# Performance work log

Measured on AMD Instinct MI355X. Metric: run time of the kernel, lower is better.

## Reference

```python
"""Hybrid bidirectional encoder trunk: 2 layers, shared weights, two request groups.

Layer 0 (even): parallel head groups of a bidirectional RG-LRU (Griffin recurrent block)
and a LongNet-style dilated sliding-window attention with ALiBi, sharing one combined
input projection and one output projection. Layer 1 (odd): multi-head latent attention
(DeepSeek-V3 style, decoupled rotary key). Each layer is followed by a SwiGLU FFN.
Pre-RMSNorm, plain residual adds, final RMSNorm.

Inputs : x_prompt (BATCH, SEQ, D_MODEL), x_sample (DEC_BATCH, DEC_SEQ, D_MODEL), weights.
Outputs: (y_prompt (BATCH, SEQ, D_MODEL), y_sample (DEC_BATCH, DEC_SEQ, D_MODEL)).
"""
import math
import jax, jax.numpy as jnp
from jax import lax

D_MODEL = 1024
BATCH = 4
SEQ = 8192
DEPTH = 2
DEC_BATCH = 4
DEC_SEQ = 4096

EPS = 1e-6
RG_WIDTH = D_MODEL // 2
RG_BLOCKS = 8
RG_BLOCK_DIM = RG_WIDTH // RG_BLOCKS
RG_CONV_W = 4
RG_C = 8.0
DA_HEADS = 8
DA_HEAD_DIM = 64
DA_WIDTH = DA_HEADS * DA_HEAD_DIM
DILATED_PATTERNS = ((128, 1), (512, 4), (2048, 16))
DA_HALF_STEPS = 64
DA_BLOCK = 64
AB_IN_COLS = 2 * RG_WIDTH + 3 * DA_WIDTH
MLA_HEADS = 16
MLA_Q_RANK = 384
MLA_KV_RANK = 256
MLA_NOPE = 64
MLA_ROPE = 32
MLA_V = 64
MLA_QK = MLA_NOPE + MLA_ROPE
MLA_IN_COLS = MLA_Q_RANK + MLA_KV_RANK + MLA_ROPE
MLA_Q_BLOCK = 128
ROPE_THETA = 10000.0
FFN_HIDDEN = int(math.ceil(8 * D_MODEL / 3 / 256) * 256)
NEG_BIG = -1e30
N_AB = (DEPTH + 1) // 2
N_C = DEPTH // 2


def _rmsnorm(x, g):
    xf = x.astype(jnp.float32)
    y = xf * lax.rsqrt(jnp.mean(xf * xf, axis=-1, keepdims=True) + EPS)
    return (y * g.astype(jnp.float32)).astype(x.dtype)


def _swiglu(h, w_gate, w_up, w_down):
    return (jax.nn.silu(h @ w_gate) * (h @ w_up)) @ w_down


def _depthwise_conv(x, w):
    C = x.shape[-1]
    return lax.conv_general_dilated(
        x, w[:, None, :], window_strides=(1,), padding=[(2, 1)],
        dimension_numbers=("NWC", "WIO", "NWC"), feature_group_count=C)


def _lin_combine(c1, c2):
    a1, b1 = c1
    a2, b2 = c2
    return a1 * a2, a2 * b1 + b2


def _rglru_direction(x, w_a, b_a, w_i, b_i, lam, reverse):
    B, S, C = x.shape
    xb = x.reshape(B, S, RG_BLOCKS, RG_BLOCK_DIM)
    r = jax.nn.sigmoid(jnp.einsum("bshi,hij->bshj", xb, w_a).reshape(B, S, C) + b_a)
    gi = jax.nn.sigmoid(jnp.einsum("bshi,hij->bshj", xb, w_i).reshape(B, S, C) + b_i)
    log_a = -RG_C * r * jax.nn.softplus(-lam.astype(jnp.float32))
    a = jnp.exp(log_a)
    u = jnp.sqrt(-jnp.expm1(2.0 * log_a)) * (gi * x)
    _, h = lax.associative_scan(_lin_combine, (a, u), reverse=reverse, axis=1)
    return h


def _dilated_branch(q, k, v, dil, slopes):
    """Banded attention within residue classes t mod dil.
    q,k,v (B,S,H,Dh). Keys at distances dil*j, |j| <= DA_HALF_STEPS.
    Returns o (B,S,H,Dh) float32 and lse (B,S,H) float32."""
    B, S, H, Dh = q.shape
    L = S // dil
    nb = -(-L // DA_BLOCK)
    Lp = nb * DA_BLOCK

    def to_res(t):
        return t.reshape(B, L, dil, H, Dh).transpose(0, 2, 1, 3, 4)

    qr = jnp.pad(to_res(q), ((0, 0), (0, 0), (0, Lp - L), (0, 0), (0, 0)))
    qr = qr.reshape(B, dil, nb, DA_BLOCK, H, Dh)

    def windows(t):
        tp = jnp.pad(to_res(t), ((0, 0), (0, 0), (DA_BLOCK, Lp - L + DA_BLOCK), (0, 0), (0, 0)))
        tp = tp.reshape(B, dil, nb + 2, DA_BLOCK, H, Dh)
        return jnp.concatenate([tp[:, :, :-2], tp[:, :, 1:-1], tp[:, :, 2:]], axis=3)

    kw = windows(k)
    vw = windows(v)
    s = jnp.einsum("bdnqhc,bdnkhc->bdnhqk", qr, kw,
                   preferred_element_type=jnp.float32) * (1.0 / math.sqrt(Dh))
    qi = jnp.arange(nb)[:, None] * DA_BLOCK + jnp.arange(DA_BLOCK)[None, :]
    kj = jnp.arange(nb)[:, None] * DA_BLOCK - DA_BLOCK + jnp.arange(3 * DA_BLOCK)[None, :]
    rel = kj[:, None, :] - qi[:, :, None]
    valid = (jnp.abs(rel) <= DA_HALF_STEPS) & (kj[:, None, :] >= 0) & (kj[:, None, :] < L)
    dist = (dil * jnp.abs(rel)).astype(jnp.float32)
    bias = -slopes[None, :, None, None] * dist[:, None, :, :]
    s = jnp.where(valid[:, None, :, :], s + bias, NEG_BIG)
    lse = jax.nn.logsumexp(s, axis=-1)
    p = jnp.exp(s - lse[..., None])
    o = jnp.einsum("bdnhqk,bdnkhc->bdnqhc", p, vw.astype(jnp.float32))
    o = o.reshape(B, dil, Lp, H, Dh)[:, :, :L].transpose(0, 2, 1, 3, 4).reshape(B, S, H, Dh)
    lse = lse.transpose(0, 1, 2, 4, 3).reshape(B, dil, Lp, H)[:, :, :L]
    lse = lse.transpose(0, 2, 1, 3).reshape(B, S, H)
    return o, lse


def _alibi_slopes(n):
    return jnp.asarray([2.0 ** (-8.0 * (h + 1) / n) for h in range(n)], dtype=jnp.float32)


def _mixer_ab(h, w_in, conv_w, conv_b, w_a, b_a, w_i, b_i, lam, w_out):
    B, S, _ = h.shape
    proj = h @ w_in
    xr, gate, q, k, v = jnp.split(proj, 5, axis=-1)
    xr = (_depthwise_conv(xr, conv_w) + conv_b).astype(jnp.float32)
    hr = (_rglru_direction(xr, w_a[0], b_a[0], w_i[0], b_i[0], lam[0], False)
          + _rglru_direction(xr, w_a[1], b_a[1], w_i[1], b_i[1], lam[1], True))
    y_rnn = jax.nn.gelu(gate.astype(jnp.float32)) * hr
    q = q.reshape(B, S, DA_HEADS, DA_HEAD_DIM)
    k = k.reshape(B, S, DA_HEADS, DA_HEAD_DIM)
    v = v.reshape(B, S, DA_HEADS, DA_HEAD_DIM)
    slopes = _alibi_slopes(DA_HEADS)
    outs, lses = [], []
    for _, dil in DILATED_PATTERNS:
        o_g, lse_g = _dilated_branch(q, k, v, dil, slopes)
        outs.append(o_g)
        lses.append(lse_g)
    wgt = jax.nn.softmax(jnp.stack(lses, axis=0), axis=0)
    o = jnp.sum(wgt[..., None] * jnp.stack(outs, axis=0), axis=0)
    y = jnp.concatenate([y_rnn, o.reshape(B, S, DA_WIDTH)], axis=-1).astype(h.dtype)
    return y @ w_out


def _rope_tables(S):
    inv_freq = 1.0 / (ROPE_THETA ** (jnp.arange(0, MLA_ROPE, 2, dtype=jnp.float32) / MLA_ROPE))
    ang = jnp.arange(S, dtype=jnp.float32)[:, None] * inv_freq[None, :]
    return jnp.cos(ang), jnp.sin(ang)


def _rope(t, cos, sin):
    t = t.astype(jnp.float32)
    t1, t2 = jnp.split(t, 2, axis=-1)
    c = cos[None, :, None, :]
    s = sin[None, :, None, :]
    return jnp.concatenate([t1 * c - t2 * s, t1 * s + t2 * c], axis=-1)


def _mixer_mla(h, w_in, q_norm, w_qb, kv_norm, w_kvb, w_out, cos, sin):
    B, S, _ = h.shape
    proj = h @ w_in
    cq = proj[..., :MLA_Q_RANK]
    ckv = proj[..., MLA_Q_RANK:MLA_Q_RANK + MLA_KV_RANK]
    k_rope = proj[..., MLA_Q_RANK + MLA_KV_RANK:]
    qh = (_rmsnorm(cq, q_norm) @ w_qb).reshape(B, S, MLA_HEADS, MLA_QK)
    kvh = (_rmsnorm(ckv, kv_norm) @ w_kvb).reshape(B, S, MLA_HEADS, MLA_NOPE + MLA_V)
    q = jnp.concatenate([qh[..., :MLA_NOPE].astype(jnp.float32),
                         _rope(qh[..., MLA_NOPE:], cos, sin)], axis=-1)
    kr = _rope(k_rope[:, :, None, :], cos, sin)
    k = jnp.concatenate([kvh[..., :MLA_NOPE].astype(jnp.float32),
                         jnp.broadcast_to(kr, (B, S, MLA_HEADS, MLA_ROPE))], axis=-1)
    v = kvh[..., MLA_NOPE:].astype(jnp.float32)
    scale = 1.0 / math.sqrt(MLA_QK)
    nq = S // MLA_Q_BLOCK
    qb = q.reshape(B, nq, MLA_Q_BLOCK, MLA_HEADS, MLA_QK).transpose(1, 0, 2, 3, 4)

    def attend(qblk):
        s = jnp.einsum("bqhc,bkhc->bhqk", qblk, k) * scale
        p = jax.nn.softmax(s, axis=-1)
        return jnp.einsum("bhqk,bkhc->bqhc", p, v)

    o = lax.map(attend, qb)
    o = o.transpose(1, 0, 2, 3, 4).reshape(B, S, MLA_HEADS * MLA_V).astype(h.dtype)
    return o @ w_out


def _trunk(x, norm_mix, norm_ffn, norm_final,
           ab_w_in, ab_conv_w, ab_conv_b, rg_w_a, rg_b_a, rg_w_i, rg_b_i, rg_lam, ab_w_out,
           mla_w_in, mla_q_norm, mla_w_qb, mla_kv_norm, mla_w_kvb, mla_w_out,
           ffn_w_gate, ffn_w_up, ffn_w_down):
    S = x.shape[1]
    cos, sin = _rope_tables(S)
    for layer in range(DEPTH):
        h = _rmsnorm(x, norm_mix[layer])
        j = layer // 2
        if layer % 2 == 0:
            y = _mixer_ab(h, ab_w_in[j], ab_conv_w[j], ab_conv_b[j], rg_w_a[j], rg_b_a[j],
                          rg_w_i[j], rg_b_i[j], rg_lam[j], ab_w_out[j])
        else:
            y = _mixer_mla(h, mla_w_in[j], mla_q_norm[j], mla_w_qb[j], mla_kv_norm[j],
                           mla_w_kvb[j], mla_w_out[j], cos, sin)
        x = x + y
        h = _rmsnorm(x, norm_ffn[layer])
        x = x + _swiglu(h, ffn_w_gate[layer], ffn_w_up[layer], ffn_w_down[layer])
    return _rmsnorm(x, norm_final)


def setup_inputs(seed: int = 0) -> dict:
    key = jax.random.key(seed)
    ks = jax.random.split(key, 32)
    f32 = jnp.float32

    def w(k, shape, fan_in, gain=1.0):
        return jax.random.normal(k, shape, f32) * (gain * fan_in ** -0.5)

    def gain(k, shape):
        return 1.0 + 0.02 * jax.random.normal(k, shape, f32)

    def bias(k, shape):
        return 0.02 * jax.random.normal(k, shape, f32)

    a0 = jax.random.uniform(ks[12], (N_AB, 2, RG_WIDTH), f32, 0.9, 0.999)
    return {
        "x_prompt": jax.random.normal(ks[0], (BATCH, SEQ, D_MODEL), f32),
        "x_sample": jax.random.normal(ks[1], (DEC_BATCH, DEC_SEQ, D_MODEL), f32),
        "norm_mix": gain(ks[2], (DEPTH, D_MODEL)),
        "norm_ffn": gain(ks[3], (DEPTH, D_MODEL)),
        "norm_final": gain(ks[4], (D_MODEL,)),
        "ab_w_in": w(ks[5], (N_AB, D_MODEL, AB_IN_COLS), D_MODEL),
        "ab_conv_w": w(ks[6], (N_AB, RG_CONV_W, RG_WIDTH), RG_CONV_W),
        "ab_conv_b": bias(ks[7], (N_AB, RG_WIDTH)),
        "rg_w_a": w(ks[8], (N_AB, 2, RG_BLOCKS, RG_BLOCK_DIM, RG_BLOCK_DIM), RG_BLOCK_DIM),
        "rg_b_a": bias(ks[9], (N_AB, 2, RG_WIDTH)),
        "rg_w_i": w(ks[10], (N_AB, 2, RG_BLOCKS, RG_BLOCK_DIM, RG_BLOCK_DIM), RG_BLOCK_DIM),
        "rg_b_i": bias(ks[11], (N_AB, 2, RG_WIDTH)),
        "rg_lam": jnp.log(a0) - jnp.log1p(-a0),
        "ab_w_out": w(ks[13], (N_AB, RG_WIDTH + DA_WIDTH, D_MODEL), RG_WIDTH + DA_WIDTH, 0.5),
        "mla_w_in": w(ks[14], (N_C, D_MODEL, MLA_IN_COLS), D_MODEL),
        "mla_q_norm": gain(ks[15], (N_C, MLA_Q_RANK)),
        "mla_w_qb": w(ks[16], (N_C, MLA_Q_RANK, MLA_HEADS * MLA_QK), MLA_Q_RANK),
        "mla_kv_norm": gain(ks[17], (N_C, MLA_KV_RANK)),
        "mla_w_kvb": w(ks[18], (N_C, MLA_KV_RANK, MLA_HEADS * (MLA_NOPE + MLA_V)), MLA_KV_RANK),
        "mla_w_out": w(ks[19], (N_C, MLA_HEADS * MLA_V, D_MODEL), MLA_HEADS * MLA_V, 0.5),
        "ffn_w_gate": w(ks[20], (DEPTH, D_MODEL, FFN_HIDDEN), D_MODEL),
        "ffn_w_up": w(ks[21], (DEPTH, D_MODEL, FFN_HIDDEN), D_MODEL),
        "ffn_w_down": w(ks[22], (DEPTH, FFN_HIDDEN, D_MODEL), FFN_HIDDEN, 0.5),
    }


def reference(x_prompt, x_sample, norm_mix, norm_ffn, norm_final,
              ab_w_in, ab_conv_w, ab_conv_b, rg_w_a, rg_b_a, rg_w_i, rg_b_i, rg_lam, ab_w_out,
              mla_w_in, mla_q_norm, mla_w_qb, mla_kv_norm, mla_w_kvb, mla_w_out,
              ffn_w_gate, ffn_w_up, ffn_w_down):
    params = (norm_mix, norm_ffn, norm_final,
              ab_w_in, ab_conv_w, ab_conv_b, rg_w_a, rg_b_a, rg_w_i, rg_b_i, rg_lam, ab_w_out,
              mla_w_in, mla_q_norm, mla_w_qb, mla_kv_norm, mla_w_kvb, mla_w_out,
              ffn_w_gate, ffn_w_up, ffn_w_down)
    y_prompt = _trunk(x_prompt, *params)
    y_sample = _trunk(x_sample, *params)
    return (y_prompt, y_sample)
```

## Files before the change

kernel.hip:

```cpp
#include <hip/hip_runtime.h>
#include <hip/hip_cooperative_groups.h>
#include <cstdint>
#include <cstdio>
namespace cg = cooperative_groups;

#ifndef SINGLE_LAUNCH
#define SINGLE_LAUNCH 1
#endif

typedef unsigned short u16;
typedef short bf16x8 __attribute__((ext_vector_type(8)));
typedef short s16x4 __attribute__((ext_vector_type(4)));
typedef float f32x16 __attribute__((ext_vector_type(16)));
typedef float f32x4 __attribute__((ext_vector_type(4)));
typedef float f32x2 __attribute__((ext_vector_type(2)));
typedef unsigned u32x4 __attribute__((ext_vector_type(4)));
typedef unsigned u32x2 __attribute__((ext_vector_type(2)));
typedef __bf16 bf2_t __attribute__((ext_vector_type(2)));
#define DI __device__ __forceinline__
#define MFMA32(a, b, c) __builtin_amdgcn_mfma_f32_32x32x16_bf16((a), (b), (c), 0, 0, 0)

constexpr int M_TOT = 49152, M_P = 32768, DM = 1024, FH = 2816;
constexpr float LOG2E = 1.4426950408889634f;
constexpr size_t MiB = 1ull << 20;
constexpr size_t WT_ABIN = 0;
constexpr size_t WT_ABOUT = WT_ABIN + 2560ull * 1024 * 2;
constexpr size_t WT_GU0 = WT_ABOUT + 1024ull * 1024 * 2;
constexpr size_t WT_DOWN0 = WT_GU0 + 5632ull * 1024 * 2;
constexpr size_t WT_MLAIN = WT_DOWN0 + 1024ull * 2816 * 2;
constexpr size_t WT_QB = WT_MLAIN + 768ull * 1024 * 2;
constexpr size_t WT_KVB = WT_QB + 1536ull * 384 * 2;
constexpr size_t WT_MLAOUT = WT_KVB + 2048ull * 256 * 2;
constexpr size_t WT_GU1 = WT_MLAOUT + 1024ull * 1024 * 2;
constexpr size_t WT_DOWN1 = WT_GU1 + 5632ull * 1024 * 2;
constexpr size_t WT_GATES = WT_DOWN1 + 1024ull * 2816 * 2;
constexpr size_t WT_END = WT_GATES + 32ull * 4096 * 2;
static_assert(WT_END <= 46 * MiB, "weights region");
constexpr size_t OFF_SUM = 46 * MiB;
constexpr size_t OFF_KR = 46 * MiB;
constexpr size_t OFF_COS = 52 * MiB;
constexpr size_t OFF_SIN = 52 * MiB + 512 * 1024;
constexpr size_t OFF_H = 54 * MiB;
constexpr size_t OFF_CQN = 54 * MiB;
constexpr size_t OFF_CKVN = 90 * MiB;
constexpr size_t OFF_O = 54 * MiB;
constexpr size_t OFF_PROJ = 150 * MiB;
constexpr size_t OFF_ACT = 150 * MiB;
constexpr size_t OFF_P2 = 150 * MiB;
constexpr size_t OFF_Q = 150 * MiB;
constexpr size_t OFF_KV = 294 * MiB;
constexpr size_t OFF_Y = 390 * MiB;
constexpr size_t OFF_CARRY = 486 * MiB;
constexpr size_t OFF_BAR = 489 * MiB;
constexpr size_t WS_NEED = 490 * MiB;

struct Params {
  const float* xin0; const float* xin1;
  const float* norm_mix; const float* norm_ffn; const float* norm_final;
  const float* ab_w_in; const float* conv_w; const float* conv_b;
  const float* w_a; const float* b_a; const float* w_i; const float* b_i; const float* lam; const float* ab_w_out;
  const float* mla_w_in; const float* q_norm; const float* w_qb; const float* kv_norm; const float* w_kvb; const float* mla_w_out;
  const float* w_gate; const float* w_up; const float* w_down;
  float* out; char* ws;
};

DI float bf2f(u16 v) { return __uint_as_float(((unsigned)v) << 16); }
DI float bfs2f(short v) { return __uint_as_float(((unsigned)(u16)v) << 16); }
DI unsigned pk2(float lo, float hi) { f32x2 v = {lo, hi}; bf2_t r = __builtin_convertvector(v, bf2_t); return __builtin_bit_cast(unsigned, r); }
DI u16 f2bf(float a) { return (u16)(pk2(a, 0.f) & 0xffffu); }
DI int crow(int r, int hi) { return (r & 3) + 8 * (r >> 2) + 4 * hi; }
DI float sigmoidf_(float x) { return 1.f / (1.f + __expf(-x)); }
DI float pl32_max(float v) { auto rr = __builtin_amdgcn_permlane32_swap(__float_as_uint(v), __float_as_uint(v), false, false); return fmaxf(__uint_as_float(rr[0]), __uint_as_float(rr[1])); }
DI float pl32_sum(float v) { auto rr = __builtin_amdgcn_permlane32_swap(__float_as_uint(v), __float_as_uint(v), false, false); return __uint_as_float(rr[0]) + __uint_as_float(rr[1]); }
DI s16x4 tr_read(unsigned addr) { s16x4 r; asm volatile("ds_read_b64_tr_b16 %0, %1" : "=&v"(r) : "v"(addr) : "memory"); return r; }
#define LGKM0() do { asm volatile("s_waitcnt lgkmcnt(0)" ::: "memory"); __builtin_amdgcn_sched_barrier(0); } while (0)
DI bf16x8 cat4(s16x4 l, s16x4 h) { return (bf16x8){l[0], l[1], l[2], l[3], h[0], h[1], h[2], h[3]}; }
DI bf16x8 pack8(const f32x16& x, int s) {
  u32x4 w = {pk2(x[8 * s + 0], x[8 * s + 1]), pk2(x[8 * s + 2], x[8 * s + 3]), pk2(x[8 * s + 4], x[8 * s + 5]), pk2(x[8 * s + 6], x[8 * s + 7])};
  return __builtin_bit_cast(bf16x8, w);
}
DI void row_info(int m, int& seq_lo, int& S) { if (m < M_P) { seq_lo = m & ~8191; S = 8192; } else { seq_lo = M_P + ((m - M_P) & ~4095); S = 4096; } }

DI void tr_job(const float* __restrict__ src, int K, int N, u16* __restrict__ dst, int mode, float* tile, int bid, int nb, int& rot) {
  const int tk = K >> 6, tn = (N + 63) >> 6, nt = tk * tn;
  const int tx = threadIdx.x & 63, ty = threadIdx.x >> 6;
  for (int t = (bid + nb - rot) % nb; t < nt; t += nb) {
    const int k0 = (t / tn) << 6, n0 = (t % tn) << 6;
    __syncthreads();
#pragma unroll 4
    for (int r = 0; r < 16; ++r) { const int kk = ty + 4 * r, n = n0 + tx; tile[kk * 65 + tx] = n < N ? src[(size_t)(k0 + kk) * N + n] : 0.f; }
    __syncthreads();
#pragma unroll 4
    for (int r = 0; r < 16; ++r) {
      const int nn = ty + 4 * r, n = n0 + nn;
      if (n < N) { const int row = mode == 0 ? n : ((n >> 5) * 64 + (n & 31) + (mode == 2 ? 32 : 0)); dst[(size_t)row * K + k0 + tx] = f2bf(tile[tx * 65 + nn]); }
    }
  }
  rot = (rot + nt) % nb;
}

DI void rmsnorm_phase(const float* __restrict__ s0, const float* __restrict__ s1, const float* __restrict__ g, u16* outb, float* outf, int gw, int nw) {
  const int lane = threadIdx.x & 63;
  for (int m = gw; m < M_TOT; m += nw) {
    const float* src = m < M_P ? s0 + (size_t)m * DM : s1 + (size_t)(m - M_P) * DM;
    f32x4 v[4];
#pragma unroll
    for (int i = 0; i < 4; ++i) v[i] = *(const f32x4*)(src + i * 256 + lane * 4);
    float ss = 0.f;
#pragma unroll
    for (int i = 0; i < 4; ++i) ss += v[i][0] * v[i][0] + v[i][1] * v[i][1] + v[i][2] * v[i][2] + v[i][3] * v[i][3];
#pragma unroll
    for (int o = 32; o > 0; o >>= 1) ss += __shfl_xor(ss, o);
    const float rs = rsqrtf(ss * (1.f / 1024.f) + 1e-6f);
#pragma unroll
    for (int i = 0; i < 4; ++i) {
      const f32x4 gg = *(const f32x4*)(g + i * 256 + lane * 4);
      const f32x4 y = v[i] * rs * gg;
      if (outb) { u32x2 w = {pk2(y[0], y[1]), pk2(y[2], y[3])}; *(u32x2*)(outb + (size_t)m * DM + i * 256 + lane * 4) = w; }
      else *(f32x4*)(outf + (size_t)m * DM + i * 256 + lane * 4) = y;
    }
  }
}

DI void prep_phase(const Params& p, char* lds, int bid, int nb) {
  float* tile = (float*)lds;
  char* ws = p.ws;
  int rot = 0;
  tr_job(p.ab_w_in, 1024, 2560, (u16*)(ws + WT_ABIN), 0, tile, bid, nb, rot);
  tr_job(p.ab_w_out, 1024, 1024, (u16*)(ws + WT_ABOUT), 0, tile, bid, nb, rot);
  tr_job(p.w_gate, 1024, FH, (u16*)(ws + WT_GU0), 1, tile, bid, nb, rot);
  tr_job(p.w_up, 1024, FH, (u16*)(ws + WT_GU0), 2, tile, bid, nb, rot);
  tr_job(p.w_gate + (size_t)1024 * FH, 1024, FH, (u16*)(ws + WT_GU1), 1, tile, bid, nb, rot);
  tr_job(p.w_up + (size_t)1024 * FH, 1024, FH, (u16*)(ws + WT_GU1), 2, tile, bid, nb, rot);
  tr_job(p.w_down, FH, 1024, (u16*)(ws + WT_DOWN0), 0, tile, bid, nb, rot);
  tr_job(p.w_down + (size_t)FH * 1024, FH, 1024, (u16*)(ws + WT_DOWN1), 0, tile, bid, nb, rot);
  tr_job(p.mla_w_in, 1024, 672, (u16*)(ws + WT_MLAIN), 0, tile, bid, nb, rot);
  tr_job(p.w_qb, 384, 1536, (u16*)(ws + WT_QB), 0, tile, bid, nb, rot);
  tr_job(p.w_kvb, 256, 2048, (u16*)(ws + WT_KVB), 0, tile, bid, nb, rot);
  tr_job(p.mla_w_out, 1024, 1024, (u16*)(ws + WT_MLAOUT), 0, tile, bid, nb, rot);
  for (int dg = 0; dg < 32; ++dg) {
    const int cb = dg & 7, gate = (dg >> 3) & 1, dir = dg >> 4;
    const float* src = (gate == 0 ? p.w_a : p.w_i) + (size_t)(dir * 8 + cb) * 4096;
    tr_job(src, 64, 64, (u16*)(ws + WT_GATES) + (size_t)dg * 4096, 0, tile, bid, nb, rot);
  }
  const int gtid = bid * 256 + threadIdx.x, gn = nb * 256;
  { u16* d = (u16*)(ws + WT_MLAIN) + (size_t)672 * 1024; for (int i = gtid; i < 96 * 1024; i += gn) d[i] = 0; }
  { float* ct = (float*)(ws + OFF_COS); float* st = (float*)(ws + OFF_SIN);
    for (int i = gtid; i < 8192 * 16; i += gn) {
      const int pos = i >> 4, k = i & 15;
      const float inv_freq = 1.0f / powf(10000.0f, (float)(2 * k) / 32.0f);
      const float ang = (float)pos * inv_freq;
      double f = (double)ang * 0.15915494309189535; f -= rint(f);
      ct[i] = __builtin_amdgcn_cosf((float)f); st[i] = __builtin_amdgcn_sinf((float)f);
    } }
  rmsnorm_phase(p.xin0, p.xin1, p.norm_mix, (u16*)(ws + OFF_H), nullptr, bid * 4 + (threadIdx.x >> 6), nb * 4);
}

constexpr int GP = 72;
enum { EPI_BF16 = 0, EPI_RESID = 1, EPI_SWIGLU = 2 };
template <int EPI>
DI void gemm_phase(const u16* __restrict__ A, int lda, const u16* __restrict__ Bt, int K, int N, u16* outb, int ldo,
                   const float* r0, const float* r1, float* outf, char* lds, int bid, int nb) {
  const int tid = threadIdx.x, lane = tid & 63, wid = tid >> 6, wr = wid >> 1, wc = wid & 1, r32 = lane & 31, hi = lane >> 5;
  u16* As = (u16*)lds; u16* Bs = As + 2 * 128 * GP;
  const int nN = N >> 7, nT = (M_TOT >> 7) * nN, nk = K >> 6;
  const int lrow = tid >> 3, lch = tid & 7;
  const bool swz = (nb == 512);
  const int GN = (nN & 3) == 0 ? 4 : 2, GM = 64 / GN, nSN = nN / GN, nST = ((M_TOT >> 7) / GM) * nSN;
  const int xcd = bid & 7, jb = bid >> 3;
  const int nIter = swz ? (nST - xcd + 7) / 8 : (nT - bid + nb - 1) / nb;
  for (int it = 0; it < nIter; ++it) {
    int tm, tn;
    if (swz) { const int st = xcd + 8 * it, sm = st / nSN, sn = st - sm * nSN; tm = sm * GM + jb / GN; tn = sn * GN + (jb % GN); }
    else { const int t = bid + it * nb; tm = t / nN; tn = t - tm * nN; }
    const u16* Ag = A + (size_t)(tm * 128 + lrow) * lda + lch * 8;
    const u16* Bg = Bt + (size_t)(tn * 128 + lrow) * K + lch * 8;
    f32x16 acc00 = {}, acc01 = {}, acc10 = {}, acc11 = {};
    u32x4 ra0[4], rb0[4], ra1[4], rb1[4];
#define G_LOAD(RA, RB, KT) do { _Pragma("unroll") for (int i = 0; i < 4; ++i) { RA[i] = *(const u32x4*)(Ag + (size_t)i * 32 * lda + (KT) * 64); RB[i] = *(const u32x4*)(Bg + (size_t)i * 32 * K + (KT) * 64); } } while (0)
#define G_STORE(RA, RB, BUF) do { u16* ad = As + (BUF) * 128 * GP; u16* bd = Bs + (BUF) * 128 * GP; _Pragma("unroll") for (int i = 0; i < 4; ++i) { *(u32x4*)(ad + (lrow + 32 * i) * GP + lch * 8) = RA[i]; *(u32x4*)(bd + (lrow + 32 * i) * GP + lch * 8) = RB[i]; } } while (0)
#define G_COMPUTE(BUF) do { const u16* as = As + (BUF) * 128 * GP + (wr * 64 + r32) * GP + hi * 8; const u16* bs = Bs + (BUF) * 128 * GP + (wc * 64 + r32) * GP + hi * 8; \
      _Pragma("unroll") for (int ks = 0; ks < 4; ++ks) { \
        const bf16x8 a0 = *(const bf16x8*)(as + ks * 16), a1 = *(const bf16x8*)(as + 32 * GP + ks * 16); \
        const bf16x8 b0 = *(const bf16x8*)(bs + ks * 16), b1 = *(const bf16x8*)(bs + 32 * GP + ks * 16); \
        acc00 = MFMA32(a0, b0, acc00); acc01 = MFMA32(a0, b1, acc01); acc10 = MFMA32(a1, b0, acc10); acc11 = MFMA32(a1, b1, acc11); } } while (0)
    G_LOAD(ra0, rb0, 0);
    G_LOAD(ra1, rb1, 1);
    G_STORE(ra0, rb0, 0);
    __syncthreads();
    for (int kt = 0; kt < nk; kt += 2) {
      if (kt + 2 < nk) G_LOAD(ra0, rb0, kt + 2);
      G_COMPUTE(0);
      G_STORE(ra1, rb1, 1);
      __syncthreads();
      if (kt + 3 < nk) G_LOAD(ra1, rb1, kt + 3);
      G_COMPUTE(1);
      if (kt + 2 < nk) G_STORE(ra0, rb0, 0);
      __syncthreads();
    }
#undef G_LOAD
#undef G_STORE
#undef G_COMPUTE
    const int mrow = tm * 128 + wr * 64;
    if constexpr (EPI == EPI_BF16) {
      const int col = tn * 128 + wc * 64 + r32;
#pragma unroll
      for (int reg = 0; reg < 16; ++reg) {
        const int rr = crow(reg, hi);
        u16* o0 = outb + (size_t)(mrow + rr) * ldo + col; u16* o1 = outb + (size_t)(mrow + 32 + rr) * ldo + col;
        o0[0] = f2bf(acc00[reg]); o0[32] = f2bf(acc01[reg]); o1[0] = f2bf(acc10[reg]); o1[32] = f2bf(acc11[reg]);
      }
    } else if constexpr (EPI == EPI_RESID) {
      const int col = tn * 128 + wc * 64 + r32;
      const float* rb_ = (tm * 128 < M_P) ? r0 : (r1 - (size_t)M_P * DM);
#pragma unroll
      for (int reg = 0; reg < 16; ++reg) {
        const int rr = crow(reg, hi);
        const size_t i0 = (size_t)(mrow + rr) * DM + col, i1 = (size_t)(mrow + 32 + rr) * DM + col;
        const float x00 = rb_[i0], x01 = rb_[i0 + 32], x10 = rb_[i1], x11 = rb_[i1 + 32];
        outf[i0] = x00 + acc00[reg]; outf[i0 + 32] = x01 + acc01[reg]; outf[i1] = x10 + acc10[reg]; outf[i1 + 32] = x11 + acc11[reg];
      }
    } else {
      const int col = (tn * 2 + wc) * 32 + r32;
#pragma unroll
      for (int reg = 0; reg < 16; ++reg) {
        const int rr = crow(reg, hi);
        const float g0 = acc00[reg], u0 = acc01[reg], g1 = acc10[reg], u1 = acc11[reg];
        outb[(size_t)(mrow + rr) * ldo + col] = f2bf(g0 * sigmoidf_(g0) * u0);
        outb[(size_t)(mrow + 32 + rr) * ldo + col] = f2bf(g1 * sigmoidf_(g1) * u1);
      }
    }
  }
}

template <bool FINAL>
DI void rg_phase(const Params& p, char* lds, int bid, int nb) {
  const int tid = threadIdx.x, lane = tid & 63, wid = tid >> 6, r32 = lane & 31, hi = lane >> 5;
  float* xcf = (float*)lds;
  u16* xcb = (u16*)(lds + 16384);
  float* Ab = (float*)(lds + 25600);
  float* U0 = (float*)(lds + 41984);
  float* U1 = (float*)(lds + 58368);
  const u16* PROJ = (const u16*)(p.ws + OFF_PROJ);
  const u16* WG = (const u16*)(p.ws + WT_GATES);
  float* SUM = (float*)(p.ws + OFF_SUM);
  const float* CARRY = (const float*)(p.ws + OFF_CARRY);
  u16* Y = (u16*)(p.ws + OFF_Y);
  for (int it = bid; it < 768 * 8; it += nb) {
    const int gc = it >> 3, cb = it & 7, m0 = gc * 64;
    int seq_lo, S; row_info(m0, seq_lo, S); const int seq_hi = seq_lo + S;
    __syncthreads();
    {
      const int ch = tid & 63, tq = tid >> 6, c = cb * 64 + ch;
      const float w0 = p.conv_w[c], w1 = p.conv_w[512 + c], w2 = p.conv_w[1024 + c], w3 = p.conv_w[1536 + c], cbias = p.conv_b[c];
      const int t0 = tq * 16;
      auto ld = [&](int t) -> float { const int m = m0 + t; return (m >= seq_lo && m < seq_hi) ? bf2f(PROJ[(size_t)m * 2560 + c]) : 0.f; };
      float xm2 = ld(t0 - 2), xm1 = ld(t0 - 1), x0 = ld(t0);
#pragma unroll 4
      for (int t = t0; t < t0 + 16; ++t) {
        const float xp1 = ld(t + 1);
        const float xc = w0 * xm2 + w1 * xm1 + w2 * x0 + w3 * xp1 + cbias;
        xcf[t * 64 + ch] = xc; xcb[t * 72 + ch] = f2bf(xc);
        xm2 = xm1; xm1 = x0; x0 = xp1;
      }
    }
    __syncthreads();
#pragma unroll 1
    for (int dir = 0; dir < 2; ++dir) {
      float* Ub = dir == 0 ? U0 : U1;
      {
        const int mt = wid >> 1, nt = wid & 1;
        f32x16 aa = {}, ai = {};
        const u16* wa = WG + (size_t)((dir * 2 + 0) * 8 + cb) * 4096 + (nt * 32 + r32) * 64 + 8 * hi;
        const u16* wi = WG + (size_t)((dir * 2 + 1) * 8 + cb) * 4096 + (nt * 32 + r32) * 64 + 8 * hi;
#pragma unroll
        for (int ks = 0; ks < 4; ++ks) {
          const bf16x8 af = *(const bf16x8*)(xcb + (mt * 32 + r32) * 72 + ks * 16 + 8 * hi);
          const bf16x8 ba = *(const bf16x8*)(wa + ks * 16), bi = *(const bf16x8*)(wi + ks * 16);
          aa = MFMA32(af, ba, aa); ai = MFMA32(af, bi, ai);
        }
        const int ch = nt * 32 + r32, c = cb * 64 + ch;
        const float bav = p.b_a[dir * 512 + c], biv = p.b_i[dir * 512 + c];
        const float sp = log1pf(__expf(-p.lam[dir * 512 + c]));
#pragma unroll
        for (int reg = 0; reg < 16; ++reg) {
          const int tok = mt * 32 + crow(reg, hi);
          const float r = sigmoidf_(aa[reg] + bav), gi = sigmoidf_(ai[reg] + biv);
          const float la = -8.f * r * sp, a = __expf(la);
          const float mult = sqrtf(fmaxf(0.f, 1.f - __expf(2.f * la)));
          Ab[tok * 64 + ch] = a; Ub[tok * 64 + ch] = mult * gi * xcf[tok * 64 + ch];
        }
      }
      __syncthreads();
      if (tid < 64) {
        const int ch = tid, c = cb * 64 + ch;
        if (!FINAL) {
          float h = 0.f, P = 1.f;
#pragma unroll 8
          for (int k = 0; k < 64; ++k) { const int t = dir == 0 ? k : 63 - k; const float a = Ab[t * 64 + ch], u = Ub[t * 64 + ch]; h = a * h + u; P *= a; }
          SUM[(size_t)((gc * 2 + dir) * 2 + 0) * 512 + c] = P; SUM[(size_t)((gc * 2 + dir) * 2 + 1) * 512 + c] = h;
        } else {
          float h = CARRY[(size_t)(gc * 2 + dir) * 512 + c];
          if (dir == 0) {
#pragma unroll 8
            for (int t = 0; t < 64; ++t) { const float a = Ab[t * 64 + ch], u = Ub[t * 64 + ch]; h = a * h + u; Ub[t * 64 + ch] = h; }
          } else {
#pragma unroll 8
            for (int k = 0; k < 64; ++k) {
              const int t = 63 - k; const float a = Ab[t * 64 + ch], u = Ub[t * 64 + ch]; h = a * h + u;
              const float gt = bf2f(PROJ[(size_t)(m0 + t) * 2560 + 512 + c]);
              const float ge = gt * sigmoidf_(1.5957691216057308f * (gt + 0.044715f * gt * gt * gt));
              Y[(size_t)(m0 + t) * 1024 + c] = f2bf(ge * (U0[t * 64 + ch] + h));
            }
          }
        }
      }
      __syncthreads();
    }
  }
}

DI void rg_carry_phase(const Params& p, int bid, int nb) {
  const float* __restrict__ SUM = (const float*)(p.ws + OFF_SUM);
  float* __restrict__ CARRY = (float*)(p.ws + OFF_CARRY);
  for (int idx = bid * 256 + threadIdx.x; idx < 8192; idx += nb * 256) {
    const int c = idx & 511, dir = (idx >> 9) & 1, seq = idx >> 10;
    const int gc0 = seq < 4 ? seq * 128 : 512 + (seq - 4) * 64, nch = seq < 4 ? 128 : 64;
    float carry = 0.f;
    for (int k0 = 0; k0 < nch; k0 += 8) {
      float P[8], Hh[8];
#pragma unroll
      for (int j = 0; j < 8; ++j) { const int k = k0 + j, gc = dir == 0 ? gc0 + k : gc0 + nch - 1 - k; P[j] = SUM[(size_t)((gc * 2 + dir) * 2 + 0) * 512 + c]; Hh[j] = SUM[(size_t)((gc * 2 + dir) * 2 + 1) * 512 + c]; }
#pragma unroll
      for (int j = 0; j < 8; ++j) { const int k = k0 + j, gc = dir == 0 ? gc0 + k : gc0 + nch - 1 - k; CARRY[(size_t)(gc * 2 + dir) * 512 + c] = carry; carry = P[j] * carry + Hh[j]; }
    }
  }
}

DI void dil_tile_info(int ti, int m0, int& d, int& u0) {
  if (ti < 5) { d = 16; u0 = m0 - 1024 + ti * 512; } else if (ti < 13) { d = 4; u0 = m0 - 256 + (ti - 5) * 128; } else { d = 1; u0 = m0 - 64 + (ti - 13) * 32; }
}
DI void dilated_phase(const Params& p, char* lds, int gw, int nw) {
  const int lane = threadIdx.x & 63, wid = threadIdx.x >> 6, r32 = lane & 31, hi = lane >> 5;
  u16* Vl = (u16*)(lds + wid * 6144);
  const unsigned vbase = (unsigned)(uintptr_t)Vl;
  const int li = lane & 15, tq = li >> 2, tp = li & 3, g1 = (lane >> 4) & 1;
  const unsigned trb = vbase + (4 * hi + tq) * 192 + (16 * g1 + 4 * tp) * 2;
  const u16* PROJ = (const u16*)(p.ws + OFF_PROJ);
  u16* Y = (u16*)(p.ws + OFF_Y);
  const int vrow = lane >> 3, vch = lane & 7;
  for (int id = gw; id < 12288; id += nw) {
    const int res = id & 15, h = (id >> 4) & 7, sp = id >> 7;
    const int m0 = sp * 512 + res;
    int seq_lo, S; row_info(sp * 512, seq_lo, S); const int seq_hi = seq_lo + S;
    const int mq = m0 + 16 * r32;
    bf16x8 qf[4];
#pragma unroll
    for (int ks = 0; ks < 4; ++ks) qf[ks] = *(const bf16x8*)(PROJ + (size_t)mq * 2560 + 1024 + h * 64 + ks * 16 + 8 * hi);
    const float slope2 = exp2f(-(float)(h + 1)) * LOG2E;
    const float c1 = 0.125f * LOG2E;
    float m_run = -1e30f, l_run = 0.f; f32x16 o0 = {}, o1 = {};
    const u16* kbase = PROJ + 1536 + h * 64 + 8 * hi;
    const u16* vbaseg = PROJ + 2048 + h * 64 + vch * 8;
    bf16x8 kf[4]; u32x4 vr[4];
    { int d, u0; dil_tile_info(0, m0, d, u0);
      const int ur = min(max(u0 + d * r32, seq_lo), seq_hi - 1);
#pragma unroll
      for (int ks = 0; ks < 4; ++ks) kf[ks] = *(const bf16x8*)(kbase + (size_t)ur * 2560 + ks * 16);
#pragma unroll
      for (int i = 0; i < 4; ++i) { const int uv = min(max(u0 + d * (vrow + 8 * i), seq_lo), seq_hi - 1); vr[i] = *(const u32x4*)(vbaseg + (size_t)uv * 2560); } }
#pragma unroll 1
    for (int ti = 0; ti < 33; ++ti) {
      int d, u0; dil_tile_info(ti, m0, d, u0);
#pragma unroll
      for (int i = 0; i < 4; ++i) *(u32x4*)(Vl + (vrow + 8 * i) * 96 + vch * 8) = vr[i];
      f32x16 pt = {};
#pragma unroll
      for (int ks = 0; ks < 4; ++ks) pt = MFMA32(kf[ks], qf[ks], pt);
      if (ti + 1 < 33) {
        int dn, un; dil_tile_info(ti + 1, m0, dn, un);
        const int ur = min(max(un + dn * r32, seq_lo), seq_hi - 1);
#pragma unroll
        for (int ks = 0; ks < 4; ++ks) kf[ks] = *(const bf16x8*)(kbase + (size_t)ur * 2560 + ks * 16);
#pragma unroll
        for (int i = 0; i < 4; ++i) { const int uv = min(max(un + dn * (vrow + 8 * i), seq_lo), seq_hi - 1); vr[i] = *(const u32x4*)(vbaseg + (size_t)uv * 2560); }
      }
      const s16x4 l00 = tr_read(trb), h00 = tr_read(trb + 8 * 192), l01 = tr_read(trb + 64), h01 = tr_read(trb + 8 * 192 + 64);
      const s16x4 l10 = tr_read(trb + 16 * 192), h10 = tr_read(trb + 24 * 192), l11 = tr_read(trb + 16 * 192 + 64), h11 = tr_read(trb + 24 * 192 + 64);
      const int du0 = u0 - mq + d * 4 * hi, lim = 64 * d;
      float pmax = -INFINITY;
#pragma unroll
      for (int reg = 0; reg < 16; ++reg) {
        const int du = du0 + d * ((reg & 3) + 8 * (reg >> 2)), u = mq + du, ad = du < 0 ? -du : du;
        const bool valid = (ad <= lim) && (u >= seq_lo) && (u < seq_hi);
        const float tv = valid ? (pt[reg] * c1 - slope2 * (float)ad) : -INFINITY;
        pt[reg] = tv; pmax = fmaxf(pmax, tv);
      }
      pmax = pl32_max(pmax);
      if (__any(pmax > m_run)) {
        const float mn = fmaxf(m_run, pmax), alpha = __builtin_amdgcn_exp2f(m_run - mn);
        m_run = mn; l_run *= alpha;
#pragma unroll
        for (int reg = 0; reg < 16; ++reg) { o0[reg] *= alpha; o1[reg] *= alpha; }
      }
      float ps = 0.f;
#pragma unroll
      for (int reg = 0; reg < 16; ++reg) { pt[reg] = __builtin_amdgcn_exp2f(pt[reg] - m_run); ps += pt[reg]; }
      ps = pl32_sum(ps);
      l_run += ps;
      const bf16x8 pb0 = pack8(pt, 0), pb1 = pack8(pt, 1);
      LGKM0();
      o0 = MFMA32(cat4(l00, h00), pb0, o0); o0 = MFMA32(cat4(l10, h10), pb1, o0);
      o1 = MFMA32(cat4(l01, h01), pb0, o1); o1 = MFMA32(cat4(l11, h11), pb1, o1);
    }
    const float inv = 1.f / l_run;
    u16* yo = Y + (size_t)mq * 1024 + 512 + h * 64 + 4 * hi;
#pragma unroll
    for (int g = 0; g < 4; ++g) {
      u32x2 w0 = {pk2(o0[4 * g] * inv, o0[4 * g + 1] * inv), pk2(o0[4 * g + 2] * inv, o0[4 * g + 3] * inv)};
      u32x2 w1 = {pk2(o1[4 * g] * inv, o1[4 * g + 1] * inv), pk2(o1[4 * g + 2] * inv, o1[4 * g + 3] * inv)};
      *(u32x2*)(yo + 8 * g) = w0; *(u32x2*)(yo + 32 + 8 * g) = w1;
    }
  }
}

DI void mla_norm_phase(const Params& p, int gw, int nw) {
  const int lane = threadIdx.x & 63;
  const u16* P2 = (const u16*)(p.ws + OFF_P2);
  u16* CQN = (u16*)(p.ws + OFF_CQN); u16* CKVN = (u16*)(p.ws + OFF_CKVN); u16* KR = (u16*)(p.ws + OFF_KR);
  const float* ct = (const float*)(p.ws + OFF_COS); const float* st = (const float*)(p.ws + OFF_SIN);
  for (int m = gw; m < M_TOT; m += nw) {
    const u16* src = P2 + (size_t)m * 768;
    float q[6], kv[4]; float sq = 0.f, skv = 0.f;
#pragma unroll
    for (int i = 0; i < 6; ++i) { q[i] = bf2f(src[i * 64 + lane]); sq += q[i] * q[i]; }
#pragma unroll
    for (int i = 0; i < 4; ++i) { kv[i] = bf2f(src[384 + i * 64 + lane]); skv += kv[i] * kv[i]; }
#pragma unroll
    for (int o = 32; o > 0; o >>= 1) { sq += __shfl_xor(sq, o); skv += __shfl_xor(skv, o); }
    const float rq = rsqrtf(sq * (1.f / 384.f) + 1e-6f), rkv = rsqrtf(skv * (1.f / 256.f) + 1e-6f);
#pragma unroll
    for (int i = 0; i < 6; ++i) CQN[(size_t)m * 384 + i * 64 + lane] = f2bf(q[i] * rq * p.q_norm[i * 64 + lane]);
#pragma unroll
    for (int i = 0; i < 4; ++i) CKVN[(size_t)m * 256 + i * 64 + lane] = f2bf(kv[i] * rkv * p.kv_norm[i * 64 + lane]);
    if (lane < 16) {
      const int pos = m < M_P ? (m & 8191) : ((m - M_P) & 4095);
      const float t1 = bf2f(src[640 + lane]), t2 = bf2f(src[656 + lane]);
      const float c = ct[pos * 16 + lane], s = st[pos * 16 + lane];
      KR[(size_t)m * 32 + lane] = f2bf(t1 * c - t2 * s); KR[(size_t)m * 32 + 16 + lane] = f2bf(t1 * s + t2 * c);
    }
  }
}

constexpr int KP = 104, VP = 96;
DI void mla_unit(const Params& p, char* lds, int seqbase, int S, int h, int qb) {
  const int tid = threadIdx.x, lane = tid & 63, wid = tid >> 6, r32 = lane & 31, hi = lane >> 5;
  u16* Kl = (u16*)lds;
  u16* Vl = (u16*)(lds + 2 * 64 * KP * 2);
  const unsigned vbase = (unsigned)(uintptr_t)Vl;
  const int li = lane & 15, tq = li >> 2, tp = li & 3, g1 = (lane >> 4) & 1;
  const unsigned trb = vbase + (4 * hi + tq) * (VP * 2) + (16 * g1 + 4 * tp) * 2;
  const u16* Q = (const u16*)(p.ws + OFF_Q); const u16* KV = (const u16*)(p.ws + OFF_KV); const u16* KR = (const u16*)(p.ws + OFF_KR);
  u16* O = (u16*)(p.ws + OFF_O);
  const float* ct = (const float*)(p.ws + OFF_COS); const float* st = (const float*)(p.ws + OFF_SIN);
  const int pos = qb * 128 + wid * 32 + r32, qrow = seqbase + pos;
  bf16x8 qf[6];
#pragma unroll
  for (int d0 = 0; d0 < 6; ++d0) qf[d0] = *(const bf16x8*)(Q + (size_t)qrow * 1536 + h * 96 + d0 * 16 + 8 * hi);
  const float C = 0.10206207261596577f * LOG2E;
#pragma unroll
  for (int j = 0; j < 8; ++j) {
    const float c = ct[pos * 16 + 8 * hi + j], s = st[pos * 16 + 8 * hi + j];
    const float t1 = bfs2f(qf[4][j]), t2 = bfs2f(qf[5][j]);
    qf[4][j] = (short)f2bf((t1 * c - t2 * s) * C); qf[5][j] = (short)f2bf((t1 * s + t2 * c) * C);
  }
#pragma unroll
  for (int d0 = 0; d0 < 4; ++d0)
#pragma unroll
    for (int j = 0; j < 8; ++j) qf[d0][j] = (short)f2bf(bfs2f(qf[d0][j]) * C);
  const u16* ksrc[3]; int kdst[3];
#pragma unroll
  for (int i = 0; i < 3; ++i) {
    const int idx = tid + 256 * i, row = idx / 12, c = idx - row * 12;
    ksrc[i] = c < 8 ? KV + (size_t)(seqbase + row) * 2048 + h * 128 + c * 8 : KR + (size_t)(seqbase + row) * 32 + (c - 8) * 8;
    kdst[i] = row * KP + c * 8;
  }
  const int kstride[3] = {0, 0, 0}; (void)kstride;
  const int vrow = tid >> 3, vc = tid & 7;
  const u16* vsrc = KV + (size_t)(seqbase + vrow) * 2048 + h * 128 + 64 + vc * 8;
  const int vdst = vrow * VP + vc * 8;
  size_t kadv[3];
#pragma unroll
  for (int i = 0; i < 3; ++i) { const int idx = tid + 256 * i, row = idx / 12, c = idx - row * 12; (void)row; kadv[i] = c < 8 ? (size_t)64 * 2048 : (size_t)64 * 32; }
  float l_run = 0.f; f32x16 o0 = {}, o1 = {}, negm = {};
  const int nkt = S >> 6;
  u32x4 rk[3], rv[2];
#pragma unroll
  for (int i = 0; i < 3; ++i) rk[i] = *(const u32x4*)(ksrc[i]);
  rv[0] = *(const u32x4*)(vsrc); rv[1] = *(const u32x4*)(vsrc + (size_t)32 * 2048);
#pragma unroll
  for (int i = 0; i < 3; ++i) *(u32x4*)(Kl + kdst[i]) = rk[i];
  *(u32x4*)(Vl + vdst) = rv[0]; *(u32x4*)(Vl + vdst + 32 * VP) = rv[1];
  __syncthreads();
#pragma unroll 1
  for (int kt = 0; kt < nkt; ++kt) {
    const int cur = kt & 1;
    if (kt + 1 < nkt) {
#pragma unroll
      for (int i = 0; i < 3; ++i) rk[i] = *(const u32x4*)(ksrc[i] + (size_t)(kt + 1) * kadv[i]);
      rv[0] = *(const u32x4*)(vsrc + (size_t)(kt + 1) * 64 * 2048); rv[1] = *(const u32x4*)(vsrc + (size_t)(kt + 1) * 64 * 2048 + (size_t)32 * 2048);
    }
    const u16* kl = Kl + cur * 64 * KP + r32 * KP + 8 * hi;
    f32x16 p0, p1;
    { const bf16x8 k0 = *(const bf16x8*)(kl), k1 = *(const bf16x8*)(kl + 32 * KP);
      p0 = MFMA32(k0, qf[0], negm); p1 = MFMA32(k1, qf[0], negm); }
#pragma unroll
    for (int d0 = 1; d0 < 6; ++d0) {
      const bf16x8 k0 = *(const bf16x8*)(kl + d0 * 16), k1 = *(const bf16x8*)(kl + 32 * KP + d0 * 16);
      p0 = MFMA32(k0, qf[d0], p0); p1 = MFMA32(k1, qf[d0], p1);
    }
    const unsigned tb = trb + cur * (64 * VP * 2), tc = tb + 64;
    const s16x4 a0 = tr_read(tb), b0 = tr_read(tb + 8 * VP * 2), a1 = tr_read(tb + 16 * VP * 2), b1 = tr_read(tb + 24 * VP * 2);
    const s16x4 a2 = tr_read(tb + 32 * VP * 2), b2 = tr_read(tb + 40 * VP * 2), a3 = tr_read(tb + 48 * VP * 2), b3 = tr_read(tb + 56 * VP * 2);
    const s16x4 c0 = tr_read(tc), d0_ = tr_read(tc + 8 * VP * 2), c1 = tr_read(tc + 16 * VP * 2), d1 = tr_read(tc + 24 * VP * 2);
    const s16x4 c2 = tr_read(tc + 32 * VP * 2), d2 = tr_read(tc + 40 * VP * 2), c3 = tr_read(tc + 48 * VP * 2), d3 = tr_read(tc + 56 * VP * 2);
    float pmax = fmaxf(p0[0], p1[0]);
#pragma unroll
    for (int r = 1; r < 16; ++r) pmax = fmaxf(pmax, fmaxf(p0[r], p1[r]));
    pmax = pl32_max(pmax);
    if (kt == 0 || __any(pmax > 8.f)) {
      const float delta = kt == 0 ? pmax : fmaxf(pmax, 0.f);
      const float alpha = kt == 0 ? 1.f : __builtin_amdgcn_exp2f(-delta);
#pragma unroll
      for (int r = 0; r < 16; ++r) { negm[r] -= delta; p0[r] -= delta; p1[r] -= delta; o0[r] *= alpha; o1[r] *= alpha; }
      l_run *= alpha;
    }
    float ps = 0.f;
#pragma unroll
    for (int r = 0; r < 16; ++r) { p0[r] = __builtin_amdgcn_exp2f(p0[r]); p1[r] = __builtin_amdgcn_exp2f(p1[r]); ps += p0[r] + p1[r]; }
    ps = pl32_sum(ps);
    l_run += ps;
    const bf16x8 pb0 = pack8(p0, 0), pb1 = pack8(p0, 1), pb2 = pack8(p1, 0), pb3 = pack8(p1, 1);
    LGKM0();
    o0 = MFMA32(cat4(a0, b0), pb0, o0); o1 = MFMA32(cat4(c0, d0_), pb0, o1);
    o0 = MFMA32(cat4(a1, b1), pb1, o0); o1 = MFMA32(cat4(c1, d1), pb1, o1);
    o0 = MFMA32(cat4(a2, b2), pb2, o0); o1 = MFMA32(cat4(c2, d2), pb2, o1);
    o0 = MFMA32(cat4(a3, b3), pb3, o0); o1 = MFMA32(cat4(c3, d3), pb3, o1);
    if (kt + 1 < nkt) {
      u16* kd = Kl + (cur ^ 1) * 64 * KP; u16* vd = Vl + (cur ^ 1) * 64 * VP;
#pragma unroll
      for (int i = 0; i < 3; ++i) *(u32x4*)(kd + kdst[i]) = rk[i];
      *(u32x4*)(vd + vdst) = rv[0]; *(u32x4*)(vd + vdst + 32 * VP) = rv[1];
    }
    __syncthreads();
  }
  const float inv = 1.f / l_run;
  u16* oo = O + (size_t)qrow * 1024 + h * 64 + 4 * hi;
#pragma unroll
  for (int g = 0; g < 4; ++g) {
    u32x2 w0 = {pk2(o0[4 * g] * inv, o0[4 * g + 1] * inv), pk2(o0[4 * g + 2] * inv, o0[4 * g + 3] * inv)};
    u32x2 w1 = {pk2(o1[4 * g] * inv, o1[4 * g + 1] * inv), pk2(o1[4 * g + 2] * inv, o1[4 * g + 3] * inv)};
    *(u32x2*)(oo + 8 * g) = w0; *(u32x2*)(oo + 32 + 8 * g) = w1;
  }
}

DI void mla_attn_phase(const Params& p, char* lds, int bid, int nb) {
  if ((nb & 7) == 0) {
    const int xcd = bid & 7, j = bid >> 3, nper = nb >> 3;
    for (int lu = j; lu < 8 * 64; lu += nper) { const int bh = (lu >> 6) * 8 + xcd, qb = lu & 63; mla_unit(p, lds, (bh >> 4) * 8192, 8192, bh & 15, qb); }
    for (int lu = j; lu < 8 * 32; lu += nper) { const int bh = (lu >> 5) * 8 + xcd, qb = lu & 31; mla_unit(p, lds, M_P + (bh >> 4) * 4096, 4096, bh & 15, qb); }
  } else {
    for (int u = bid; u < 4096; u += nb) { const int bh = u >> 6, qb = u & 63; mla_unit(p, lds, (bh >> 4) * 8192, 8192, bh & 15, qb); }
    for (int u = bid; u < 2048; u += nb) { const int bh = u >> 5, qb = u & 31; mla_unit(p, lds, M_P + (bh >> 4) * 4096, 4096, bh & 15, qb); }
  }
}

#define XB_TMO      128
#define XB_XCNT(j)  (256  + 64 * (j))
#define XB_XSUB(j)  (1280 + 64 * (j))
#define XB_XGEN(j)  (2304 + 64 * (j))
#define XB_TOP      3328
#define XB_TOPGEN   3392
#define XCD_BAR_WORDS 3456
#define XB_SPIN_CAP (1u << 20)
#define LAS __attribute__((address_space(3)))
DI unsigned xb_ld(unsigned* p) { return __hip_atomic_load(p, __ATOMIC_RELAXED, __HIP_MEMORY_SCOPE_AGENT); }
DI unsigned xb_add(unsigned* p, unsigned v) { return __hip_atomic_fetch_add(p, v, __ATOMIC_RELAXED, __HIP_MEMORY_SCOPE_AGENT); }
DI unsigned xb_xcc_id() { return (unsigned)__builtin_amdgcn_s_getreg((3 << 11) | 20) & 0xFu; }
#define XB_SPIN(cond, bar) do { unsigned _sp = 0; while (cond) { __builtin_amdgcn_s_sleep(1); \
    if ((++_sp & 255u) == 0u) { if (xb_ld(&(bar)[XB_TMO])) break; if (_sp > XB_SPIN_CAP) { atomicAdd(&(bar)[XB_TMO], 1u); break; } } } } while (0)
struct XcdBarrier { unsigned* bar; unsigned x; volatile LAS unsigned* st; };
DI XcdBarrier xcd_barrier_post(unsigned* bar, volatile LAS unsigned* st) {
  XcdBarrier b; b.bar = bar; b.x = xb_xcc_id(); b.st = st;
  if (threadIdx.x == 0) (void)xb_add(&bar[XB_XCNT(b.x)], 1u);
  return b;
}
DI void xcd_barrier_complete(unsigned* bar, unsigned x, unsigned& nloc, unsigned& nx) {
  const unsigned G = gridDim.x * gridDim.y * gridDim.z;
  unsigned sum, cnt, mine, sp = 0u;
  for (;;) {
    sum = 0u; cnt = 0u; mine = 0u;
#pragma unroll
    for (unsigned j = 0; j < 16; ++j) { const unsigned c = xb_ld(&bar[XB_XCNT(j)]); sum += c; cnt += (c > 0u) ? 1u : 0u; mine = (j == x) ? c : mine; }
    if (sum == G) break;
    __builtin_amdgcn_s_sleep(1);
    if ((++sp & 255u) == 0u) { if (xb_ld(&bar[XB_TMO])) break; if (sp > XB_SPIN_CAP) { atomicAdd(&bar[XB_TMO], 1u); break; } }
  }
  nloc = mine > 0u ? mine : 1u; nx = cnt > 0u ? cnt : 1u;
}
DI void xcd_barrier(const XcdBarrier& b) {
  asm volatile("s_waitcnt vmcnt(0)" ::: "memory");
  __syncthreads();
  if (threadIdx.x == 0) {
    unsigned* bar = b.bar;
    __builtin_amdgcn_s_waitcnt(0);
    unsigned nloc = b.st[0], nx = b.st[1];
    if (nloc == 0u) { xcd_barrier_complete(bar, b.x, nloc, nx); b.st[0] = nloc; b.st[1] = nx; }
    const unsigned old = xb_add(&bar[XB_XSUB(b.x)], 1u);
    const unsigned gen = old / nloc;
    if (old + 1u == (gen + 1u) * nloc) {
      __builtin_amdgcn_fence(__ATOMIC_RELEASE, "agent");
      asm volatile("s_waitcnt vmcnt(0)" ::: "memory");
      const unsigned og = xb_add(&bar[XB_TOP], 1u);
      const unsigned tg = og / nx;
      if (og + 1u == (tg + 1u) * nx) xb_add(&bar[XB_TOPGEN], 1u);
      else XB_SPIN(xb_ld(&bar[XB_TOPGEN]) == tg, bar);
      __builtin_amdgcn_fence(__ATOMIC_ACQUIRE, "agent");
      xb_add(&bar[XB_XGEN(b.x)], 1u);
      asm volatile("s_waitcnt vmcnt(0)" ::: "memory");
    } else {
      XB_SPIN(xb_ld(&bar[XB_XGEN(b.x)]) == gen, bar);
      __builtin_amdgcn_fence(__ATOMIC_ACQUIRE, "agent");
      asm volatile("s_waitcnt vmcnt(0)" ::: "memory");
    }
  }
  __syncthreads();
}

constexpr int N_PHASES = 19;
constexpr int LDS_BYTES = 74752;
__global__ void __launch_bounds__(256, 2) mega(Params p, int ph_lo, int ph_hi) {
  __shared__ __attribute__((aligned(16))) char lds[LDS_BYTES];
  const int bid = blockIdx.x, nb = gridDim.x;
  const int gw = bid * 4 + (threadIdx.x >> 6), nw = nb * 4;
  char* ws = p.ws;
  float* out1 = p.out + (size_t)M_P * DM;
  __shared__ uint4 xb_words;
  if (threadIdx.x == 0) xb_words = make_uint4(0u, 0u, 0u, 0u);
  __syncthreads();
  XcdBarrier xb; xb.bar = (unsigned*)(ws + OFF_BAR); xb.x = 0; xb.st = (volatile LAS unsigned*)&xb_words;
  if (ph_hi - ph_lo > 1) xb = xcd_barrier_post((unsigned*)(ws + OFF_BAR), (volatile LAS unsigned*)&xb_words);
  if (ph_lo < 0) cg::this_grid().sync();
#ifndef DUP_MASK
#define DUP_MASK 0
#endif
#define PHASE(k, ...) do { if (ph_lo <= (k) && (k) < ph_hi) { __VA_ARGS__ if ((DUP_MASK >> (k)) & 1) { xcd_barrier(xb); __VA_ARGS__ } } if (ph_lo <= (k) && (k) + 1 < ph_hi) xcd_barrier(xb); } while (0)
  PHASE(0, prep_phase(p, lds, bid, nb););
  PHASE(1, gemm_phase<EPI_BF16>((const u16*)(ws + OFF_H), 1024, (const u16*)(ws + WT_ABIN), 1024, 2560, (u16*)(ws + OFF_PROJ), 2560, nullptr, nullptr, nullptr, lds, bid, nb););
  PHASE(2, rg_phase<false>(p, lds, bid, nb); __syncthreads(); dilated_phase(p, lds, gw, nw););
  PHASE(3, rg_carry_phase(p, bid, nb););
  PHASE(4, rg_phase<true>(p, lds, bid, nb););
  PHASE(5, gemm_phase<EPI_RESID>((const u16*)(ws + OFF_Y), 1024, (const u16*)(ws + WT_ABOUT), 1024, 1024, nullptr, 0, p.xin0, p.xin1, p.out, lds, bid, nb););
  PHASE(6, rmsnorm_phase(p.out, out1, p.norm_ffn, (u16*)(ws + OFF_H), nullptr, gw, nw););
  PHASE(7, gemm_phase<EPI_SWIGLU>((const u16*)(ws + OFF_H), 1024, (const u16*)(ws + WT_GU0), 1024, 5632, (u16*)(ws + OFF_ACT), FH, nullptr, nullptr, nullptr, lds, bid, nb););
  PHASE(8, gemm_phase<EPI_RESID>((const u16*)(ws + OFF_ACT), FH, (const u16*)(ws + WT_DOWN0), FH, 1024, nullptr, 0, p.out, out1, p.out, lds, bid, nb););
  PHASE(9, rmsnorm_phase(p.out, out1, p.norm_mix + 1024, (u16*)(ws + OFF_H), nullptr, gw, nw););
  PHASE(10, gemm_phase<EPI_BF16>((const u16*)(ws + OFF_H), 1024, (const u16*)(ws + WT_MLAIN), 1024, 768, (u16*)(ws + OFF_P2), 768, nullptr, nullptr, nullptr, lds, bid, nb););
  PHASE(11, mla_norm_phase(p, gw, nw););
  PHASE(12, gemm_phase<EPI_BF16>((const u16*)(ws + OFF_CQN), 384, (const u16*)(ws + WT_QB), 384, 1536, (u16*)(ws + OFF_Q), 1536, nullptr, nullptr, nullptr, lds, bid, nb); gemm_phase<EPI_BF16>((const u16*)(ws + OFF_CKVN), 256, (const u16*)(ws + WT_KVB), 256, 2048, (u16*)(ws + OFF_KV), 2048, nullptr, nullptr, nullptr, lds, bid, nb););
  PHASE(13, mla_attn_phase(p, lds, bid, nb););
  PHASE(14, gemm_phase<EPI_RESID>((const u16*)(ws + OFF_O), 1024, (const u16*)(ws + WT_MLAOUT), 1024, 1024, nullptr, 0, p.out, out1, p.out, lds, bid, nb););
  PHASE(15, rmsnorm_phase(p.out, out1, p.norm_ffn + 1024, (u16*)(ws + OFF_H), nullptr, gw, nw););
  PHASE(16, gemm_phase<EPI_SWIGLU>((const u16*)(ws + OFF_H), 1024, (const u16*)(ws + WT_GU1), 1024, 5632, (u16*)(ws + OFF_ACT), FH, nullptr, nullptr, nullptr, lds, bid, nb););
  PHASE(17, gemm_phase<EPI_RESID>((const u16*)(ws + OFF_ACT), FH, (const u16*)(ws + WT_DOWN1), FH, 1024, nullptr, 0, p.out, out1, p.out, lds, bid, nb););
  PHASE(18, rmsnorm_phase(p.out, out1, p.norm_final, nullptr, p.out, gw, nw););
#undef PHASE
}

extern "C" void kernel_launch(void* const* d_in, const int* in_sizes, int n_in, void* d_out, int out_size, void* d_ws, size_t ws_size, hipStream_t stream) {
  static int grid_blocks = 0;
  if (!grid_blocks) {
    int dev = 0, cus = 0, per_cu = 0;
    hipGetDevice(&dev);
    hipDeviceGetAttribute(&cus, hipDeviceAttributeMultiprocessorCount, dev);
    hipOccupancyMaxActiveBlocksPerMultiprocessor(&per_cu, mega, 256, 0);
    if (per_cu > 2) per_cu = 2;
    if (per_cu < 1) per_cu = 1;
    grid_blocks = cus * per_cu;
  }
  if (n_in != 23 || ws_size < WS_NEED) { fprintf(stderr, "kernel_launch: bad inputs n_in=%d ws=%zu\n", n_in, ws_size); return; }
  Params p{};
  p.xin0 = (const float*)d_in[0]; p.xin1 = (const float*)d_in[1];
  p.norm_mix = (const float*)d_in[2]; p.norm_ffn = (const float*)d_in[3]; p.norm_final = (const float*)d_in[4];
  p.ab_w_in = (const float*)d_in[5]; p.conv_w = (const float*)d_in[6]; p.conv_b = (const float*)d_in[7];
  p.w_a = (const float*)d_in[8]; p.b_a = (const float*)d_in[9]; p.w_i = (const float*)d_in[10]; p.b_i = (const float*)d_in[11];
  p.lam = (const float*)d_in[12]; p.ab_w_out = (const float*)d_in[13];
  p.mla_w_in = (const float*)d_in[14]; p.q_norm = (const float*)d_in[15]; p.w_qb = (const float*)d_in[16]; p.kv_norm = (const float*)d_in[17];
  p.w_kvb = (const float*)d_in[18]; p.mla_w_out = (const float*)d_in[19];
  p.w_gate = (const float*)d_in[20]; p.w_up = (const float*)d_in[21]; p.w_down = (const float*)d_in[22];
  p.out = (float*)d_out; p.ws = (char*)d_ws;
#if SINGLE_LAUNCH
  hipMemsetAsync((char*)d_ws + OFF_BAR, 0, XCD_BAR_WORDS * 4, stream);
  int lo = 0, hi = N_PHASES;
  void* args[] = {&p, &lo, &hi};
  hipError_t e = hipLaunchCooperativeKernel((void*)mega, dim3(grid_blocks), dim3(256), args, 0, stream);
  if (e != hipSuccess) fprintf(stderr, "cooperative launch failed: %s (grid %d)\n", hipGetErrorString(e), grid_blocks);
#else
  for (int ph = 0; ph < N_PHASES; ++ph) hipLaunchKernelGGL(mega, dim3(grid_blocks), dim3(256), 0, stream, p, ph, ph + 1);
#endif
}
```

Before: 7.612 ms.

## Fuse two 256-thread blocks into one 512-thread block with 256x256 GEMM tiles

Launches one 512-thread block per CU that acts as two logical 256-thread halves, each with its own LDS half, for the non-GEMM phases. The GEMM phases use the whole block and full LDS with 256x256 output tiles, 8 waves, and a finer interleaving of loads, LDS stores and MFMAs. The RG-LRU phase keeps gate weights in registers and prefetches the next item's input. Loops are made uniform across halves so block-wide barriers stay safe. The aim is more operand reuse per tile and better latency hiding, at the cost of higher register pressure, more tail imbalance from fewer large tiles, and a riskier synchronisation design.

```diff
diff --git a/kernel.hip b/kernel.hip
--- a/kernel.hip
+++ b/kernel.hip
@@ -18,6 +18,7 @@
 typedef unsigned u32x2 __attribute__((ext_vector_type(2)));
 typedef __bf16 bf2_t __attribute__((ext_vector_type(2)));
 #define DI __device__ __forceinline__
+#define VT ((int)(threadIdx.x & 255))
 #define MFMA32(a, b, c) __builtin_amdgcn_mfma_f32_32x32x16_bf16((a), (b), (c), 0, 0, 0)
 
 constexpr int M_TOT = 49152, M_P = 32768, DM = 1024, FH = 2816;
@@ -83,17 +84,23 @@
 
 DI void tr_job(const float* __restrict__ src, int K, int N, u16* __restrict__ dst, int mode, float* tile, int bid, int nb, int& rot) {
   const int tk = K >> 6, tn = (N + 63) >> 6, nt = tk * tn;
-  const int tx = threadIdx.x & 63, ty = threadIdx.x >> 6;
-  for (int t = (bid + nb - rot) % nb; t < nt; t += nb) {
+  const int tx = VT & 63, ty = VT >> 6;
+  const int t0 = (bid + nb - rot) % nb, nit = (nt + nb - 1) / nb;
+  for (int i = 0; i < nit; ++i) {
+    const int t = t0 + i * nb; const bool act = t < nt;
     const int k0 = (t / tn) << 6, n0 = (t % tn) << 6;
     __syncthreads();
+    if (act) {
 #pragma unroll 4
-    for (int r = 0; r < 16; ++r) { const int kk = ty + 4 * r, n = n0 + tx; tile[kk * 65 + tx] = n < N ? src[(size_t)(k0 + kk) * N + n] : 0.f; }
+      for (int r = 0; r < 16; ++r) { const int kk = ty + 4 * r, n = n0 + tx; tile[kk * 65 + tx] = n < N ? src[(size_t)(k0 + kk) * N + n] : 0.f; }
+    }
     __syncthreads();
+    if (act) {
 #pragma unroll 4
-    for (int r = 0; r < 16; ++r) {
-      const int nn = ty + 4 * r, n = n0 + nn;
-      if (n < N) { const int row = mode == 0 ? n : ((n >> 5) * 64 + (n & 31) + (mode == 2 ? 32 : 0)); dst[(size_t)row * K + k0 + tx] = f2bf(tile[tx * 65 + nn]); }
+      for (int r = 0; r < 16; ++r) {
+        const int nn = ty + 4 * r, n = n0 + nn;
+        if (n < N) { const int row = mode == 0 ? n : ((n >> 5) * 64 + (n & 31) + (mode == 2 ? 32 : 0)); dst[(size_t)row * K + k0 + tx] = f2bf(tile[tx * 65 + nn]); }
+      }
     }
   }
   rot = (rot + nt) % nb;
@@ -143,7 +150,7 @@
     const float* src = (gate == 0 ? p.w_a : p.w_i) + (size_t)(dir * 8 + cb) * 4096;
     tr_job(src, 64, 64, (u16*)(ws + WT_GATES) + (size_t)dg * 4096, 0, tile, bid, nb, rot);
   }
-  const int gtid = bid * 256 + threadIdx.x, gn = nb * 256;
+  const int gtid = bid * 256 + VT, gn = nb * 256;
   { u16* d = (u16*)(ws + WT_MLAIN) + (size_t)672 * 1024; for (int i = gtid; i < 96 * 1024; i += gn) d[i] = 0; }
   { float* ct = (float*)(ws + OFF_COS); float* st = (float*)(ws + OFF_SIN);
     for (int i = gtid; i < 8192 * 16; i += gn) {
@@ -153,7 +160,7 @@
       double f = (double)ang * 0.15915494309189535; f -= rint(f);
       ct[i] = __builtin_amdgcn_cosf((float)f); st[i] = __builtin_amdgcn_sinf((float)f);
     } }
-  rmsnorm_phase(p.xin0, p.xin1, p.norm_mix, (u16*)(ws + OFF_H), nullptr, bid * 4 + (threadIdx.x >> 6), nb * 4);
+  rmsnorm_phase(p.xin0, p.xin1, p.norm_mix, (u16*)(ws + OFF_H), nullptr, bid * 4 + (VT >> 6), nb * 4);
 }
 
 constexpr int GP = 72;
@@ -161,169 +168,225 @@
 template <int EPI>
 DI void gemm_phase(const u16* __restrict__ A, int lda, const u16* __restrict__ Bt, int K, int N, u16* outb, int ldo,
                    const float* r0, const float* r1, float* outf, char* lds, int bid, int nb) {
-  const int tid = threadIdx.x, lane = tid & 63, wid = tid >> 6, wr = wid >> 1, wc = wid & 1, r32 = lane & 31, hi = lane >> 5;
-  u16* As = (u16*)lds; u16* Bs = As + 2 * 128 * GP;
-  const int nN = N >> 7, nT = (M_TOT >> 7) * nN, nk = K >> 6;
+  const int tid = threadIdx.x, lane = tid & 63, wid = tid >> 6, wr = wid >> 2, wc = wid & 3, r32 = lane & 31, hi = lane >> 5;
+  u16* As = (u16*)lds; u16* Bs = As + 2 * 256 * GP;
+  const int nN = N >> 8, nM = M_TOT >> 8, nT = nM * nN, nk = K >> 6;
   const int lrow = tid >> 3, lch = tid & 7;
-  const bool swz = (nb == 512);
-  const int GN = (nN & 3) == 0 ? 4 : 2, GM = 64 / GN, nSN = nN / GN, nST = ((M_TOT >> 7) / GM) * nSN;
+  const bool swz = (nb == 256);
+  const int GN = (nN & 1) == 0 ? 2 : 1, GM = 32 / GN, nSN = nN / GN, nST = (nM / GM) * nSN;
   const int xcd = bid & 7, jb = bid >> 3;
   const int nIter = swz ? (nST - xcd + 7) / 8 : (nT - bid + nb - 1) / nb;
   for (int it = 0; it < nIter; ++it) {
     int tm, tn;
     if (swz) { const int st = xcd + 8 * it, sm = st / nSN, sn = st - sm * nSN; tm = sm * GM + jb / GN; tn = sn * GN + (jb % GN); }
     else { const int t = bid + it * nb; tm = t / nN; tn = t - tm * nN; }
-    const u16* Ag = A + (size_t)(tm * 128 + lrow) * lda + lch * 8;
-    const u16* Bg = Bt + (size_t)(tn * 128 + lrow) * K + lch * 8;
-    f32x16 acc00 = {}, acc01 = {}, acc10 = {}, acc11 = {};
+    const u16* Ag = A + (size_t)(tm * 256 + lrow) * lda + lch * 8;
+    const u16* Bg = Bt + (size_t)(tn * 256 + lrow) * K + lch * 8;
+    f32x16 acc[4][2];
+#pragma unroll
+    for (int i = 0; i < 4; ++i) { acc[i][0] = f32x16{}; acc[i][1] = f32x16{}; }
     u32x4 ra0[4], rb0[4], ra1[4], rb1[4];
-#define G_LOAD(RA, RB, KT) do { _Pragma("unroll") for (int i = 0; i < 4; ++i) { RA[i] = *(const u32x4*)(Ag + (size_t)i * 32 * lda + (KT) * 64); RB[i] = *(const u32x4*)(Bg + (size_t)i * 32 * K + (KT) * 64); } } while (0)
-#define G_STORE(RA, RB, BUF) do { u16* ad = As + (BUF) * 128 * GP; u16* bd = Bs + (BUF) * 128 * GP; _Pragma("unroll") for (int i = 0; i < 4; ++i) { *(u32x4*)(ad + (lrow + 32 * i) * GP + lch * 8) = RA[i]; *(u32x4*)(bd + (lrow + 32 * i) * GP + lch * 8) = RB[i]; } } while (0)
-#define G_COMPUTE(BUF) do { const u16* as = As + (BUF) * 128 * GP + (wr * 64 + r32) * GP + hi * 8; const u16* bs = Bs + (BUF) * 128 * GP + (wc * 64 + r32) * GP + hi * 8; \
-      _Pragma("unroll") for (int ks = 0; ks < 4; ++ks) { \
-        const bf16x8 a0 = *(const bf16x8*)(as + ks * 16), a1 = *(const bf16x8*)(as + 32 * GP + ks * 16); \
-        const bf16x8 b0 = *(const bf16x8*)(bs + ks * 16), b1 = *(const bf16x8*)(bs + 32 * GP + ks * 16); \
-        acc00 = MFMA32(a0, b0, acc00); acc01 = MFMA32(a0, b1, acc01); acc10 = MFMA32(a1, b0, acc10); acc11 = MFMA32(a1, b1, acc11); } } while (0)
+#define SB() __builtin_amdgcn_sched_barrier(0)
+#define G_LOAD(RA, RB, KT) do { _Pragma("unroll") for (int i = 0; i < 4; ++i) { RA[i] = *(const u32x4*)(Ag + (size_t)i * 64 * lda + (KT) * 64); RB[i] = *(const u32x4*)(Bg + (size_t)i * 64 * K + (KT) * 64); } } while (0)
+#define G_STORE_A(RA, BUF) do { u16* ad = As + (BUF) * 256 * GP; _Pragma("unroll") for (int i = 0; i < 4; ++i) *(u32x4*)(ad + (lrow + 64 * i) * GP + lch * 8) = RA[i]; } while (0)
+#define G_STORE_B(RB, BUF) do { u16* bd = Bs + (BUF) * 256 * GP; _Pragma("unroll") for (int i = 0; i < 4; ++i) *(u32x4*)(bd + (lrow + 64 * i) * GP + lch * 8) = RB[i]; } while (0)
+#define G_MMA(BUF, KS) do { const u16* as = As + (BUF) * 256 * GP + (wr * 128 + r32) * GP + hi * 8 + (KS) * 16; const u16* bs = Bs + (BUF) * 256 * GP + (wc * 64 + r32) * GP + hi * 8 + (KS) * 16; \
+        const bf16x8 b0 = *(const bf16x8*)(bs), b1 = *(const bf16x8*)(bs + 32 * GP); \
+        _Pragma("unroll") for (int i = 0; i < 4; ++i) { const bf16x8 a = *(const bf16x8*)(as + i * 32 * GP); \
+          acc[i][0] = MFMA32(a, b0, acc[i][0]); acc[i][1] = MFMA32(a, b1, acc[i][1]); } } while (0)
+#define G_ITER(BUF, RAC, RBC, RAN, RBN, KT) do { \
+      if ((KT) + 2 < nk) G_LOAD(RAC, RBC, (KT) + 2); \
+      SB(); G_MMA(BUF, 0); SB(); \
+      if ((KT) + 1 < nk) G_STORE_A(RAN, (BUF) ^ 1); \
+      SB(); G_MMA(BUF, 1); SB(); \
+      if ((KT) + 1 < nk) G_STORE_B(RBN, (BUF) ^ 1); \
+      SB(); G_MMA(BUF, 2); G_MMA(BUF, 3); SB(); \
+      __syncthreads(); } while (0)
     G_LOAD(ra0, rb0, 0);
     G_LOAD(ra1, rb1, 1);
-    G_STORE(ra0, rb0, 0);
+    G_STORE_A(ra0, 0); G_STORE_B(rb0, 0);
     __syncthreads();
     for (int kt = 0; kt < nk; kt += 2) {
-      if (kt + 2 < nk) G_LOAD(ra0, rb0, kt + 2);
-      G_COMPUTE(0);
-      G_STORE(ra1, rb1, 1);
-      __syncthreads();
-      if (kt + 3 < nk) G_LOAD(ra1, rb1, kt + 3);
-      G_COMPUTE(1);
-      if (kt + 2 < nk) G_STORE(ra0, rb0, 0);
-      __syncthreads();
+      G_ITER(0, ra0, rb0, ra1, rb1, kt);
+      G_ITER(1, ra1, rb1, ra0, rb0, kt + 1);
     }
 #undef G_LOAD
-#undef G_STORE
-#undef G_COMPUTE
-    const int mrow = tm * 128 + wr * 64;
+#undef G_STORE_A
+#undef G_STORE_B
+#undef G_MMA
+#undef G_ITER
+    const int mrow = tm * 256 + wr * 128;
     if constexpr (EPI == EPI_BF16) {
-      const int col = tn * 128 + wc * 64 + r32;
-#pragma unroll
-      for (int reg = 0; reg < 16; ++reg) {
-        const int rr = crow(reg, hi);
-        u16* o0 = outb + (size_t)(mrow + rr) * ldo + col; u16* o1 = outb + (size_t)(mrow + 32 + rr) * ldo + col;
-        o0[0] = f2bf(acc00[reg]); o0[32] = f2bf(acc01[reg]); o1[0] = f2bf(acc10[reg]); o1[32] = f2bf(acc11[reg]);
-      }
+      const int col = tn * 256 + wc * 64 + r32;
+#pragma unroll
+      for (int i = 0; i < 4; ++i)
+#pragma unroll
+        for (int reg = 0; reg < 16; ++reg) {
+          u16* o0 = outb + (size_t)(mrow + i * 32 + crow(reg, hi)) * ldo + col;
+          o0[0] = f2bf(acc[i][0][reg]); o0[32] = f2bf(acc[i][1][reg]);
+        }
     } else if constexpr (EPI == EPI_RESID) {
-      const int col = tn * 128 + wc * 64 + r32;
-      const float* rb_ = (tm * 128 < M_P) ? r0 : (r1 - (size_t)M_P * DM);
-#pragma unroll
-      for (int reg = 0; reg < 16; ++reg) {
-        const int rr = crow(reg, hi);
-        const size_t i0 = (size_t)(mrow + rr) * DM + col, i1 = (size_t)(mrow + 32 + rr) * DM + col;
-        const float x00 = rb_[i0], x01 = rb_[i0 + 32], x10 = rb_[i1], x11 = rb_[i1 + 32];
-        outf[i0] = x00 + acc00[reg]; outf[i0 + 32] = x01 + acc01[reg]; outf[i1] = x10 + acc10[reg]; outf[i1 + 32] = x11 + acc11[reg];
-      }
+      const int col = tn * 256 + wc * 64 + r32;
+      const float* rb_ = (tm * 256 < M_P) ? r0 : (r1 - (size_t)M_P * DM);
+#pragma unroll
+      for (int i = 0; i < 4; ++i)
+#pragma unroll
+        for (int reg = 0; reg < 16; ++reg) {
+          const size_t i0 = (size_t)(mrow + i * 32 + crow(reg, hi)) * DM + col;
+          const float x0 = rb_[i0], x1 = rb_[i0 + 32];
+          outf[i0] = x0 + acc[i][0][reg]; outf[i0 + 32] = x1 + acc[i][1][reg];
+        }
     } else {
-      const int col = (tn * 2 + wc) * 32 + r32;
-#pragma unroll
-      for (int reg = 0; reg < 16; ++reg) {
-        const int rr = crow(reg, hi);
-        const float g0 = acc00[reg], u0 = acc01[reg], g1 = acc10[reg], u1 = acc11[reg];
-        outb[(size_t)(mrow + rr) * ldo + col] = f2bf(g0 * sigmoidf_(g0) * u0);
-        outb[(size_t)(mrow + 32 + rr) * ldo + col] = f2bf(g1 * sigmoidf_(g1) * u1);
-      }
+      const int col = (tn * 4 + wc) * 32 + r32;
+#pragma unroll
+      for (int i = 0; i < 4; ++i)
+#pragma unroll
+        for (int reg = 0; reg < 16; ++reg) {
+          const float g0 = acc[i][0][reg], u0 = acc[i][1][reg];
+          outb[(size_t)(mrow + i * 32 + crow(reg, hi)) * ldo + col] = f2bf(g0 * sigmoidf_(g0) * u0);
+        }
     }
   }
 }
 
 template <bool FINAL>
 DI void rg_phase(const Params& p, char* lds, int bid, int nb) {
-  const int tid = threadIdx.x, lane = tid & 63, wid = tid >> 6, r32 = lane & 31, hi = lane >> 5;
-  float* xcf = (float*)lds;
-  u16* xcb = (u16*)(lds + 16384);
-  float* Ab = (float*)(lds + 25600);
-  float* U0 = (float*)(lds + 41984);
-  float* U1 = (float*)(lds + 58368);
+  const int tid = VT, lane = tid & 63, wid = tid >> 6, r32 = lane & 31, hi = lane >> 5;
+  u16* xcb = (u16*)lds;
+  float* A0 = (float*)(lds + 9216);
+  float* U0 = (float*)(lds + 9216 + 16384);
+  float* A1 = (float*)(lds + 9216 + 32768);
+  float* U1 = (float*)(lds + 9216 + 49152);
+  u16* raw = (u16*)A1;
   const u16* PROJ = (const u16*)(p.ws + OFF_PROJ);
   const u16* WG = (const u16*)(p.ws + WT_GATES);
   float* SUM = (float*)(p.ws + OFF_SUM);
   const float* CARRY = (const float*)(p.ws + OFF_CARRY);
   u16* Y = (u16*)(p.ws + OFF_Y);
-  for (int it = bid; it < 768 * 8; it += nb) {
+  const int NIT = 768 * 8, nit = (NIT + nb - 1) / nb;
+  const int mt = wid >> 1, nt = wid & 1;
+  int cb_loaded = -1;
+  bf16x8 bfr[2][2][4];
+  float w0 = 0.f, w1 = 0.f, w2 = 0.f, w3 = 0.f, cbias = 0.f, bav[2] = {0.f, 0.f}, biv[2] = {0.f, 0.f}, spv[2] = {0.f, 0.f};
+  u32x4 rr[3], rg[2], rrn[3], rgn[2];
+  auto load_item = [&](int it, u32x4 (&xr)[3], u32x4 (&xg)[2]) {
     const int gc = it >> 3, cb = it & 7, m0 = gc * 64;
     int seq_lo, S; row_info(m0, seq_lo, S); const int seq_hi = seq_lo + S;
+#pragma unroll
+    for (int i = 0; i < 3; ++i) {
+      const int c = tid + 256 * i, row = c >> 3, ch8 = c & 7, m = m0 - 2 + row;
+      xr[i] = (c < 536 && m >= seq_lo && m < seq_hi) ? *(const u32x4*)(PROJ + (size_t)m * 2560 + cb * 64 + ch8 * 8) : (u32x4){0u, 0u, 0u, 0u};
+    }
+    if (FINAL) {
+#pragma unroll
+      for (int i = 0; i < 2; ++i) { const int c = tid + 256 * i, row = c >> 3, ch8 = c & 7; xg[i] = *(const u32x4*)(PROJ + (size_t)(m0 + row) * 2560 + 512 + cb * 64 + ch8 * 8); }
+    }
+  };
+  { const int it = bid < NIT ? bid : NIT - 1; load_item(it, rr, rg); }
+  for (int k = 0; k < nit; ++k) {
+    const int it0 = bid + k * nb, it = it0 < NIT ? it0 : NIT - 1;
+    const int gc = it >> 3, cb = it & 7, m0 = gc * 64;
+    if (cb != cb_loaded) {
+      cb_loaded = cb;
+#pragma unroll
+      for (int dir = 0; dir < 2; ++dir)
+#pragma unroll
+        for (int g = 0; g < 2; ++g)
+#pragma unroll
+          for (int ks = 0; ks < 4; ++ks)
+            bfr[dir][g][ks] = *(const bf16x8*)(WG + (size_t)((dir * 2 + g) * 8 + cb) * 4096 + (nt * 32 + r32) * 64 + ks * 16 + 8 * hi);
+      const int cc = cb * 64 + (tid & 63);
+      w0 = p.conv_w[cc]; w1 = p.conv_w[512 + cc]; w2 = p.conv_w[1024 + cc]; w3 = p.conv_w[1536 + cc]; cbias = p.conv_b[cc];
+      const int cg_ = cb * 64 + nt * 32 + r32;
+#pragma unroll
+      for (int dir = 0; dir < 2; ++dir) { bav[dir] = p.b_a[dir * 512 + cg_]; biv[dir] = p.b_i[dir * 512 + cg_]; spv[dir] = log1pf(__expf(-p.lam[dir * 512 + cg_])); }
+    }
+    __syncthreads();
+#pragma unroll
+    for (int i = 0; i < 3; ++i) { const int c = tid + 256 * i; if (c < 536) *(u32x4*)(raw + c * 8) = rr[i]; }
+    { const int itn0 = bid + (k + 1) * nb, itn = itn0 < NIT ? itn0 : NIT - 1; load_item(itn, rrn, rgn); }
     __syncthreads();
     {
-      const int ch = tid & 63, tq = tid >> 6, c = cb * 64 + ch;
-      const float w0 = p.conv_w[c], w1 = p.conv_w[512 + c], w2 = p.conv_w[1024 + c], w3 = p.conv_w[1536 + c], cbias = p.conv_b[c];
-      const int t0 = tq * 16;
-      auto ld = [&](int t) -> float { const int m = m0 + t; return (m >= seq_lo && m < seq_hi) ? bf2f(PROJ[(size_t)m * 2560 + c]) : 0.f; };
-      float xm2 = ld(t0 - 2), xm1 = ld(t0 - 1), x0 = ld(t0);
-#pragma unroll 4
+      const int ch = tid & 63, t0 = (tid >> 6) * 16;
+      float xm2 = bf2f(raw[(t0) * 64 + ch]), xm1 = bf2f(raw[(t0 + 1) * 64 + ch]), x0 = bf2f(raw[(t0 + 2) * 64 + ch]);
+#pragma unroll
       for (int t = t0; t < t0 + 16; ++t) {
-        const float xp1 = ld(t + 1);
-        const float xc = w0 * xm2 + w1 * xm1 + w2 * x0 + w3 * xp1 + cbias;
-        xcf[t * 64 + ch] = xc; xcb[t * 72 + ch] = f2bf(xc);
+        const float xp1 = bf2f(raw[(t + 3) * 64 + ch]);
+        xcb[t * 72 + ch] = f2bf(w0 * xm2 + w1 * xm1 + w2 * x0 + w3 * xp1 + cbias);
         xm2 = xm1; xm1 = x0; x0 = xp1;
       }
     }
     __syncthreads();
-#pragma unroll 1
-    for (int dir = 0; dir < 2; ++dir) {
-      float* Ub = dir == 0 ? U0 : U1;
-      {
-        const int mt = wid >> 1, nt = wid & 1;
+    {
+      bf16x8 af[4];
+#pragma unroll
+      for (int ks = 0; ks < 4; ++ks) af[ks] = *(const bf16x8*)(xcb + (mt * 32 + r32) * 72 + ks * 16 + 8 * hi);
+      const int ch = nt * 32 + r32;
+      float xc[16];
+#pragma unroll
+      for (int reg = 0; reg < 16; ++reg) xc[reg] = bf2f(xcb[(mt * 32 + crow(reg, hi)) * 72 + ch]);
+#pragma unroll
+      for (int dir = 0; dir < 2; ++dir) {
         f32x16 aa = {}, ai = {};
-        const u16* wa = WG + (size_t)((dir * 2 + 0) * 8 + cb) * 4096 + (nt * 32 + r32) * 64 + 8 * hi;
-        const u16* wi = WG + (size_t)((dir * 2 + 1) * 8 + cb) * 4096 + (nt * 32 + r32) * 64 + 8 * hi;
-#pragma unroll
-        for (int ks = 0; ks < 4; ++ks) {
-          const bf16x8 af = *(const bf16x8*)(xcb + (mt * 32 + r32) * 72 + ks * 16 + 8 * hi);
-          const bf16x8 ba = *(const bf16x8*)(wa + ks * 16), bi = *(const bf16x8*)(wi + ks * 16);
-          aa = MFMA32(af, ba, aa); ai = MFMA32(af, bi, ai);
-        }
-        const int ch = nt * 32 + r32, c = cb * 64 + ch;
-        const float bav = p.b_a[dir * 512 + c], biv = p.b_i[dir * 512 + c];
-        const float sp = log1pf(__expf(-p.lam[dir * 512 + c]));
+#pragma unroll
+        for (int ks = 0; ks < 4; ++ks) { aa = MFMA32(af[ks], bfr[dir][0][ks], aa); ai = MFMA32(af[ks], bfr[dir][1][ks], ai); }
+        float* Ab = dir == 0 ? A0 : A1; float* Ub = dir == 0 ? U0 : U1;
 #pragma unroll
         for (int reg = 0; reg < 16; ++reg) {
           const int tok = mt * 32 + crow(reg, hi);
-          const float r = sigmoidf_(aa[reg] + bav), gi = sigmoidf_(ai[reg] + biv);
-          const float la = -8.f * r * sp, a = __expf(la);
+          const float r = sigmoidf_(aa[reg] + bav[dir]), gi = sigmoidf_(ai[reg] + biv[dir]);
+          const float la = -8.f * r * spv[dir], a = __expf(la);
           const float mult = sqrtf(fmaxf(0.f, 1.f - __expf(2.f * la)));
-          Ab[tok * 64 + ch] = a; Ub[tok * 64 + ch] = mult * gi * xcf[tok * 64 + ch];
+          Ab[tok * 64 + ch] = a; Ub[tok * 64 + ch] = mult * gi * xc[reg];
         }
       }
+    }
+    __syncthreads();
+    if (wid < 2) {
+      const int dir = wid, ch = lane, c = cb * 64 + ch;
+      float* Ab = dir == 0 ? A0 : A1; float* Ub = dir == 0 ? U0 : U1;
+      if (!FINAL) {
+        float h = 0.f, P = 1.f;
+#pragma unroll 16
+        for (int kk = 0; kk < 64; ++kk) { const int t = dir == 0 ? kk : 63 - kk; const float a = Ab[t * 64 + ch], u = Ub[t * 64 + ch]; h = a * h + u; P *= a; }
+        SUM[(size_t)((gc * 2 + dir) * 2 + 0) * 512 + c] = P; SUM[(size_t)((gc * 2 + dir) * 2 + 1) * 512 + c] = h;
+      } else {
+        float h = CARRY[(size_t)(gc * 2 + dir) * 512 + c];
+#pragma unroll 16
+        for (int kk = 0; kk < 64; ++kk) { const int t = dir == 0 ? kk : 63 - kk; const float a = Ab[t * 64 + ch], u = Ub[t * 64 + ch]; h = a * h + u; Ub[t * 64 + ch] = h; }
+      }
+    }
+    if (FINAL) {
       __syncthreads();
-      if (tid < 64) {
-        const int ch = tid, c = cb * 64 + ch;
-        if (!FINAL) {
-          float h = 0.f, P = 1.f;
-#pragma unroll 8
-          for (int k = 0; k < 64; ++k) { const int t = dir == 0 ? k : 63 - k; const float a = Ab[t * 64 + ch], u = Ub[t * 64 + ch]; h = a * h + u; P *= a; }
-          SUM[(size_t)((gc * 2 + dir) * 2 + 0) * 512 + c] = P; SUM[(size_t)((gc * 2 + dir) * 2 + 1) * 512 + c] = h;
-        } else {
-          float h = CARRY[(size_t)(gc * 2 + dir) * 512 + c];
-          if (dir == 0) {
-#pragma unroll 8
-            for (int t = 0; t < 64; ++t) { const float a = Ab[t * 64 + ch], u = Ub[t * 64 + ch]; h = a * h + u; Ub[t * 64 + ch] = h; }
-          } else {
-#pragma unroll 8
-            for (int k = 0; k < 64; ++k) {
-              const int t = 63 - k; const float a = Ab[t * 64 + ch], u = Ub[t * 64 + ch]; h = a * h + u;
-              const float gt = bf2f(PROJ[(size_t)(m0 + t) * 2560 + 512 + c]);
-              const float ge = gt * sigmoidf_(1.5957691216057308f * (gt + 0.044715f * gt * gt * gt));
-              Y[(size_t)(m0 + t) * 1024 + c] = f2bf(ge * (U0[t * 64 + ch] + h));
-            }
-          }
+#pragma unroll
+      for (int i = 0; i < 2; ++i) {
+        const int c = tid + 256 * i, t = c >> 3, ch8 = c & 7;
+        const f32x4 ha = *(const f32x4*)(U0 + t * 64 + ch8 * 8), hb = *(const f32x4*)(U0 + t * 64 + ch8 * 8 + 4);
+        const f32x4 hc = *(const f32x4*)(U1 + t * 64 + ch8 * 8), hd = *(const f32x4*)(U1 + t * 64 + ch8 * 8 + 4);
+        float hs[8] = {ha[0] + hc[0], ha[1] + hc[1], ha[2] + hc[2], ha[3] + hc[3], hb[0] + hd[0], hb[1] + hd[1], hb[2] + hd[2], hb[3] + hd[3]};
+        float yv[8];
+#pragma unroll
+        for (int j = 0; j < 8; ++j) {
+          const unsigned wv = rg[i][j >> 1];
+          const float gt = __uint_as_float((j & 1) ? (wv & 0xffff0000u) : (wv << 16));
+          const float ge = gt * sigmoidf_(1.5957691216057308f * (gt + 0.044715f * gt * gt * gt));
+          yv[j] = ge * hs[j];
         }
+        u32x4 o = {pk2(yv[0], yv[1]), pk2(yv[2], yv[3]), pk2(yv[4], yv[5]), pk2(yv[6], yv[7])};
+        *(u32x4*)(Y + (size_t)(m0 + t) * 1024 + cb * 64 + ch8 * 8) = o;
       }
-      __syncthreads();
-    }
+    }
+#pragma unroll
+    for (int i = 0; i < 3; ++i) rr[i] = rrn[i];
+#pragma unroll
+    for (int i = 0; i < 2; ++i) rg[i] = rgn[i];
   }
 }
 
 DI void rg_carry_phase(const Params& p, int bid, int nb) {
   const float* __restrict__ SUM = (const float*)(p.ws + OFF_SUM);
   float* __restrict__ CARRY = (float*)(p.ws + OFF_CARRY);
-  for (int idx = bid * 256 + threadIdx.x; idx < 8192; idx += nb * 256) {
+  for (int idx = bid * 256 + VT; idx < 8192; idx += nb * 256) {
     const int c = idx & 511, dir = (idx >> 9) & 1, seq = idx >> 10;
     const int gc0 = seq < 4 ? seq * 128 : 512 + (seq - 4) * 64, nch = seq < 4 ? 128 : 64;
     float carry = 0.f;
@@ -341,7 +404,7 @@
   if (ti < 5) { d = 16; u0 = m0 - 1024 + ti * 512; } else if (ti < 13) { d = 4; u0 = m0 - 256 + (ti - 5) * 128; } else { d = 1; u0 = m0 - 64 + (ti - 13) * 32; }
 }
 DI void dilated_phase(const Params& p, char* lds, int gw, int nw) {
-  const int lane = threadIdx.x & 63, wid = threadIdx.x >> 6, r32 = lane & 31, hi = lane >> 5;
+  const int lane = VT & 63, wid = VT >> 6, r32 = lane & 31, hi = lane >> 5;
   u16* Vl = (u16*)(lds + wid * 6144);
   const unsigned vbase = (unsigned)(uintptr_t)Vl;
   const int li = lane & 15, tq = li >> 2, tp = li & 3, g1 = (lane >> 4) & 1;
@@ -454,7 +517,7 @@
 
 constexpr int KP = 104, VP = 96;
 DI void mla_unit(const Params& p, char* lds, int seqbase, int S, int h, int qb) {
-  const int tid = threadIdx.x, lane = tid & 63, wid = tid >> 6, r32 = lane & 31, hi = lane >> 5;
+  const int tid = VT, lane = tid & 63, wid = tid >> 6, r32 = lane & 31, hi = lane >> 5;
   u16* Kl = (u16*)lds;
   u16* Vl = (u16*)(lds + 2 * 64 * KP * 2);
   const unsigned vbase = (unsigned)(uintptr_t)Vl;
@@ -564,15 +627,9 @@
   }
 }
 
-DI void mla_attn_phase(const Params& p, char* lds, int bid, int nb) {
-  if ((nb & 7) == 0) {
-    const int xcd = bid & 7, j = bid >> 3, nper = nb >> 3;
-    for (int lu = j; lu < 8 * 64; lu += nper) { const int bh = (lu >> 6) * 8 + xcd, qb = lu & 63; mla_unit(p, lds, (bh >> 4) * 8192, 8192, bh & 15, qb); }
-    for (int lu = j; lu < 8 * 32; lu += nper) { const int bh = (lu >> 5) * 8 + xcd, qb = lu & 31; mla_unit(p, lds, M_P + (bh >> 4) * 4096, 4096, bh & 15, qb); }
-  } else {
-    for (int u = bid; u < 4096; u += nb) { const int bh = u >> 6, qb = u & 63; mla_unit(p, lds, (bh >> 4) * 8192, 8192, bh & 15, qb); }
-    for (int u = bid; u < 2048; u += nb) { const int bh = u >> 5, qb = u & 31; mla_unit(p, lds, M_P + (bh >> 4) * 4096, 4096, bh & 15, qb); }
-  }
+DI void mla_attn_phase(const Params& p, char* lds, int xcd, int j, int nper) {
+  for (int lu0 = j; lu0 - j < 8 * 64; lu0 += nper) { const int lu = lu0 < 8 * 64 ? lu0 : 8 * 64 - 1; const int bh = (lu >> 6) * 8 + xcd, qb = lu & 63; mla_unit(p, lds, (bh >> 4) * 8192, 8192, bh & 15, qb); }
+  for (int lu0 = j; lu0 - j < 8 * 32; lu0 += nper) { const int lu = lu0 < 8 * 32 ? lu0 : 8 * 32 - 1; const int bh = (lu >> 5) * 8 + xcd, qb = lu & 31; mla_unit(p, lds, M_P + (bh >> 4) * 4096, 4096, bh & 15, qb); }
 }
 
 #define XB_TMO      128
@@ -638,11 +695,15 @@
 }
 
 constexpr int N_PHASES = 19;
-constexpr int LDS_BYTES = 74752;
-__global__ void __launch_bounds__(256, 2) mega(Params p, int ph_lo, int ph_hi) {
-  __shared__ __attribute__((aligned(16))) char lds[LDS_BYTES];
-  const int bid = blockIdx.x, nb = gridDim.x;
-  const int gw = bid * 4 + (threadIdx.x >> 6), nw = nb * 4;
+constexpr int HALF_LDS = 74752;
+constexpr int LDS_BYTES = 2 * HALF_LDS;
+__global__ void __launch_bounds__(512, 2) mega(Params p, int ph_lo, int ph_hi) {
+  __shared__ __attribute__((aligned(16))) char lds_all[LDS_BYTES];
+  const int rbid = blockIdx.x, rnb = gridDim.x;
+  const int half = __builtin_amdgcn_readfirstlane((int)(threadIdx.x >> 8));
+  const int bid = rbid * 2 + half, nb = rnb * 2;
+  char* lds = lds_all + half * HALF_LDS;
+  const int gw = bid * 4 + __builtin_amdgcn_readfirstlane(VT >> 6), nw = nb * 4;
   char* ws = p.ws;
   float* out1 = p.out + (size_t)M_P * DM;
   __shared__ uint4 xb_words;
@@ -656,23 +717,23 @@
 #endif
 #define PHASE(k, ...) do { if (ph_lo <= (k) && (k) < ph_hi) { __VA_ARGS__ if ((DUP_MASK >> (k)) & 1) { xcd_barrier(xb); __VA_ARGS__ } } if (ph_lo <= (k) && (k) + 1 < ph_hi) xcd_barrier(xb); } while (0)
   PHASE(0, prep_phase(p, lds, bid, nb););
-  PHASE(1, gemm_phase<EPI_BF16>((const u16*)(ws + OFF_H), 1024, (const u16*)(ws + WT_ABIN), 1024, 2560, (u16*)(ws + OFF_PROJ), 2560, nullptr, nullptr, nullptr, lds, bid, nb););
+  PHASE(1, gemm_phase<EPI_BF16>((const u16*)(ws + OFF_H), 1024, (const u16*)(ws + WT_ABIN), 1024, 2560, (u16*)(ws + OFF_PROJ), 2560, nullptr, nullptr, nullptr, lds_all, rbid, rnb););
   PHASE(2, rg_phase<false>(p, lds, bid, nb); __syncthreads(); dilated_phase(p, lds, gw, nw););
   PHASE(3, rg_carry_phase(p, bid, nb););
   PHASE(4, rg_phase<true>(p, lds, bid, nb););
-  PHASE(5, gemm_phase<EPI_RESID>((const u16*)(ws + OFF_Y), 1024, (const u16*)(ws + WT_ABOUT), 1024, 1024, nullptr, 0, p.xin0, p.xin1, p.out, lds, bid, nb););
+  PHASE(5, gemm_phase<EPI_RESID>((const u16*)(ws + OFF_Y), 1024, (const u16*)(ws + WT_ABOUT), 1024, 1024, nullptr, 0, p.xin0, p.xin1, p.out, lds_all, rbid, rnb););
   PHASE(6, rmsnorm_phase(p.out, out1, p.norm_ffn, (u16*)(ws + OFF_H), nullptr, gw, nw););
-  PHASE(7, gemm_phase<EPI_SWIGLU>((const u16*)(ws + OFF_H), 1024, (const u16*)(ws + WT_GU0), 1024, 5632, (u16*)(ws + OFF_ACT), FH, nullptr, nullptr, nullptr, lds, bid, nb););
-  PHASE(8, gemm_phase<EPI_RESID>((const u16*)(ws + OFF_ACT), FH, (const u16*)(ws + WT_DOWN0), FH, 1024, nullptr, 0, p.out, out1, p.out, lds, bid, nb););
+  PHASE(7, gemm_phase<EPI_SWIGLU>((const u16*)(ws + OFF_H), 1024, (const u16*)(ws + WT_GU0), 1024, 5632, (u16*)(ws + OFF_ACT), FH, nullptr, nullptr, nullptr, lds_all, rbid, rnb););
+  PHASE(8, gemm_phase<EPI_RESID>((const u16*)(ws + OFF_ACT), FH, (const u16*)(ws + WT_DOWN0), FH, 1024, nullptr, 0, p.out, out1, p.out, lds_all, rbid, rnb););
   PHASE(9, rmsnorm_phase(p.out, out1, p.norm_mix + 1024, (u16*)(ws + OFF_H), nullptr, gw, nw););
-  PHASE(10, gemm_phase<EPI_BF16>((const u16*)(ws + OFF_H), 1024, (const u16*)(ws + WT_MLAIN), 1024, 768, (u16*)(ws + OFF_P2), 768, nullptr, nullptr, nullptr, lds, bid, nb););
+  PHASE(10, gemm_phase<EPI_BF16>((const u16*)(ws + OFF_H), 1024, (const u16*)(ws + WT_MLAIN), 1024, 768, (u16*)(ws + OFF_P2), 768, nullptr, nullptr, nullptr, lds_all, rbid, rnb););
   PHASE(11, mla_norm_phase(p, gw, nw););
-  PHASE(12, gemm_phase<EPI_BF16>((const u16*)(ws + OFF_CQN), 384, (const u16*)(ws + WT_QB), 384, 1536, (u16*)(ws + OFF_Q), 1536, nullptr, nullptr, nullptr, lds, bid, nb); gemm_phase<EPI_BF16>((const u16*)(ws + OFF_CKVN), 256, (const u16*)(ws + WT_KVB), 256, 2048, (u16*)(ws + OFF_KV), 2048, nullptr, nullptr, nullptr, lds, bid, nb););
-  PHASE(13, mla_attn_phase(p, lds, bid, nb););
-  PHASE(14, gemm_phase<EPI_RESID>((const u16*)(ws + OFF_O), 1024, (const u16*)(ws + WT_MLAOUT), 1024, 1024, nullptr, 0, p.out, out1, p.out, lds, bid, nb););
+  PHASE(12, gemm_phase<EPI_BF16>((const u16*)(ws + OFF_CQN), 384, (const u16*)(ws + WT_QB), 384, 1536, (u16*)(ws + OFF_Q), 1536, nullptr, nullptr, nullptr, lds_all, rbid, rnb); gemm_phase<EPI_BF16>((const u16*)(ws + OFF_CKVN), 256, (const u16*)(ws + WT_KVB), 256, 2048, (u16*)(ws + OFF_KV), 2048, nullptr, nullptr, nullptr, lds_all, rbid, rnb););
+  PHASE(13, mla_attn_phase(p, lds, rbid & 7, (rbid >> 3) * 2 + half, (rnb >> 3) * 2););
+  PHASE(14, gemm_phase<EPI_RESID>((const u16*)(ws + OFF_O), 1024, (const u16*)(ws + WT_MLAOUT), 1024, 1024, nullptr, 0, p.out, out1, p.out, lds_all, rbid, rnb););
   PHASE(15, rmsnorm_phase(p.out, out1, p.norm_ffn + 1024, (u16*)(ws + OFF_H), nullptr, gw, nw););
-  PHASE(16, gemm_phase<EPI_SWIGLU>((const u16*)(ws + OFF_H), 1024, (const u16*)(ws + WT_GU1), 1024, 5632, (u16*)(ws + OFF_ACT), FH, nullptr, nullptr, nullptr, lds, bid, nb););
-  PHASE(17, gemm_phase<EPI_RESID>((const u16*)(ws + OFF_ACT), FH, (const u16*)(ws + WT_DOWN1), FH, 1024, nullptr, 0, p.out, out1, p.out, lds, bid, nb););
+  PHASE(16, gemm_phase<EPI_SWIGLU>((const u16*)(ws + OFF_H), 1024, (const u16*)(ws + WT_GU1), 1024, 5632, (u16*)(ws + OFF_ACT), FH, nullptr, nullptr, nullptr, lds_all, rbid, rnb););
+  PHASE(17, gemm_phase<EPI_RESID>((const u16*)(ws + OFF_ACT), FH, (const u16*)(ws + WT_DOWN1), FH, 1024, nullptr, 0, p.out, out1, p.out, lds_all, rbid, rnb););
   PHASE(18, rmsnorm_phase(p.out, out1, p.norm_final, nullptr, p.out, gw, nw););
 #undef PHASE
 }
@@ -683,8 +744,8 @@
     int dev = 0, cus = 0, per_cu = 0;
     hipGetDevice(&dev);
     hipDeviceGetAttribute(&cus, hipDeviceAttributeMultiprocessorCount, dev);
-    hipOccupancyMaxActiveBlocksPerMultiprocessor(&per_cu, mega, 256, 0);
-    if (per_cu > 2) per_cu = 2;
+    hipOccupancyMaxActiveBlocksPerMultiprocessor(&per_cu, mega, 512, 0);
+    if (per_cu > 1) per_cu = 1;
     if (per_cu < 1) per_cu = 1;
     grid_blocks = cus * per_cu;
   }
@@ -703,9 +764,9 @@
   hipMemsetAsync((char*)d_ws + OFF_BAR, 0, XCD_BAR_WORDS * 4, stream);
   int lo = 0, hi = N_PHASES;
   void* args[] = {&p, &lo, &hi};
-  hipError_t e = hipLaunchCooperativeKernel((void*)mega, dim3(grid_blocks), dim3(256), args, 0, stream);
+  hipError_t e = hipLaunchCooperativeKernel((void*)mega, dim3(grid_blocks), dim3(512), args, 0, stream);
   if (e != hipSuccess) fprintf(stderr, "cooperative launch failed: %s (grid %d)\n", hipGetErrorString(e), grid_blocks);
 #else
-  for (int ph = 0; ph < N_PHASES; ++ph) hipLaunchKernelGGL(mega, dim3(grid_blocks), dim3(256), 0, stream, p, ph, ph + 1);
+  for (int ph = 0; ph < N_PHASES; ++ph) hipLaunchKernelGGL(mega, dim3(grid_blocks), dim3(512), 0, stream, p, ph, ph + 1);
 #endif
 }
```

Result: faster. 7.124 ms (-6.4%).
